# Optimization experiments

Measured on AMD Instinct MI355X. Metric: run time of the kernel, lower is better.

The kernel has to match this reference:

```python
"""One inference step of a hybrid streaming encoder trunk (DEPTH layers) for two request groups sharing the same weights.

Each layer: RMSNorm -> ONE combined input projection whose columns are partitioned among three parallel head groups
(A: Griffin RG-LRU with width-4 causal conv and GeLU gate branch, B: gated linear attention (GLA, chunked, low-rank gate),
C: Mamba-2 SSD with grouped B/C, causal conv on x/B/C, SiLU gate) -> concat -> ONE output projection -> residual;
RMSNorm -> gated MLP with causal width-3 depthwise conv on the gate branch -> residual;
per-layer input embedding p[i] projected to D_MODEL, times a sigmoid gate from the (normalised) residual -> residual.
Final RMSNorm. All mixers are per-frame causal (hence chunk-causal). No positional encoding.

Inputs: x_prompt (BATCH,SEQ,D_MODEL), x_sample (DEC_BATCH,DEC_SEQ,D_MODEL),
  state_lru_conv (DEPTH,DEC_BATCH,3,D_LRU), state_lru_h (DEPTH,DEC_BATCH,D_LRU),
  state_gla (DEPTH,DEC_BATCH,GLA_HEADS,GLA_DK,GLA_DV), state_ssd_conv (DEPTH,DEC_BATCH,3,SSD_XBC),
  state_ssd (DEPTH,DEC_BATCH,SSD_HEADS,SSD_HEAD_DIM,SSD_STATE), state_ffn_conv (DEPTH,DEC_BATCH,2,D_FF),
  p_prompt (DEPTH,BATCH,SEQ,256), p_sample (DEPTH,DEC_BATCH,DEC_SEQ,256), then weights (leading DEPTH axis).
Output tuple:
  y_prompt (BATCH,SEQ,D_MODEL), y_sample (DEC_BATCH,DEC_SEQ,D_MODEL),
  prompt states (leading DEPTH,BATCH): lru_conv (..,3,D_LRU), lru_h (..,D_LRU), gla (..,GLA_HEADS,GLA_DK,GLA_DV),
    ssd_conv (..,3,SSD_XBC), ssd (..,SSD_HEADS,SSD_HEAD_DIM,SSD_STATE), ffn_conv (..,2,D_FF),
  sample states (leading DEPTH,DEC_BATCH) in the same six layouts.
"""
import math
import jax
import jax.numpy as jnp
from jax import lax
import numpy as np

D_MODEL = 1024
BATCH = 2
SEQ = 8192
DEPTH = 2
DEC_BATCH = 8
DEC_SEQ = 64

CHUNK = 64
EPS = 1e-6
D_PLE = 256
D_FF = 3072
FFN_CONV = 3
D_LRU = 512
LRU_HEADS = 8
LRU_HEAD_DIM = D_LRU // LRU_HEADS
LRU_CONV = 4
LRU_C = 8.0
GLA_HEADS = 4
GLA_DK = 64
GLA_DV = 128
GLA_KEY = GLA_HEADS * GLA_DK
GLA_VAL = GLA_HEADS * GLA_DV
GLA_RANK = 16
GLA_TAU = 16.0
SSD_HEADS = 8
SSD_HEAD_DIM = 64
SSD_INNER = SSD_HEADS * SSD_HEAD_DIM
SSD_GROUPS = 2
SSD_STATE = 128
SSD_CONV = 4
SSD_XBC = SSD_INNER + 2 * SSD_GROUPS * SSD_STATE
D_MIX = D_LRU + GLA_VAL + SSD_INNER
IN_WIDTHS = (D_LRU, D_LRU, GLA_KEY, GLA_KEY, GLA_VAL, GLA_VAL, GLA_RANK, SSD_INNER, SSD_XBC, SSD_HEADS)
D_IN = D_LRU * 2 + GLA_KEY * 2 + GLA_VAL * 2 + GLA_RANK + SSD_INNER + SSD_XBC + SSD_HEADS


def rmsnorm(x, g):
    xf = x.astype(jnp.float32)
    y = xf * lax.rsqrt(jnp.mean(xf * xf, axis=-1, keepdims=True) + EPS)
    return (y * g.astype(jnp.float32)).astype(x.dtype)


def causal_dwconv(x, buf, w, b):
    T = x.shape[1]
    width = w.shape[0]
    xp = jnp.concatenate([buf.astype(x.dtype), x], axis=1)
    y = b
    for j in range(width):
        y = y + xp[:, j:j + T] * w[j]
    return y, xp[:, T:].astype(buf.dtype)


def _linear_combine(left, right):
    a1, b1 = left
    a2, b2 = right
    return a1 * a2, a2 * b1 + b2


def rglru_mixer(xb, gb, conv_buf, h0, conv_w, conv_b, w_r, b_r, w_i, b_i, lam):
    """Griffin recurrent block: conv -> RG-LRU, times GeLU gate branch."""
    B, T, _ = xb.shape
    f32 = jnp.float32
    xc, new_buf = causal_dwconv(xb, conv_buf, conv_w, conv_b)
    xh = xc.reshape(B, T, LRU_HEADS, LRU_HEAD_DIM)
    r = jax.nn.sigmoid((jnp.einsum('bthi,hij->bthj', xh, w_r).reshape(B, T, D_LRU) + b_r).astype(f32))
    i_g = jax.nn.sigmoid((jnp.einsum('bthi,hij->bthj', xh, w_i).reshape(B, T, D_LRU) + b_i).astype(f32))
    log_a = -LRU_C * jax.nn.softplus(-lam.astype(f32)) * r
    a = jnp.exp(log_a)
    u = jnp.sqrt(-jnp.expm1(2.0 * log_a)) * (i_g * xc.astype(f32))
    u = u.at[:, 0].add(a[:, 0] * h0.astype(f32))
    _, h = lax.associative_scan(_linear_combine, (a, u), axis=1)
    y = h * jax.nn.gelu(gb.astype(f32), approximate=True)
    return y.astype(xb.dtype), new_buf, h[:, -1].astype(h0.dtype)


def gla_mixer(q, k, v, g, lr, S0, w_lr, b_lr, norm_g):
    """Gated linear attention: S_t = diag(alpha_t) S_{t-1} + k_t^T v_t ; o_t = q_t S_t (chunked, per-token causal)."""
    B, T, _ = q.shape
    L = min(CHUNK, T)
    N = T // L
    f32 = jnp.float32
    log_alpha = jax.nn.log_sigmoid((lr @ w_lr + b_lr).astype(f32)) / GLA_TAU
    shp_k = (B, N, L, GLA_HEADS, GLA_DK)
    qc = q.astype(f32).reshape(shp_k) * (GLA_DK ** -0.5)
    kc = k.astype(f32).reshape(shp_k)
    vc = v.astype(f32).reshape(B, N, L, GLA_HEADS, GLA_DV)
    cum = jnp.cumsum(log_alpha.reshape(shp_k), axis=2)
    last = cum[:, :, -1]
    q_dec = qc * jnp.exp(cum)
    k_inv = kc * jnp.exp(-cum)
    k_end = kc * jnp.exp(last[:, :, None] - cum)
    mask = jnp.tril(jnp.ones((L, L), dtype=bool))
    scores = jnp.where(mask, jnp.einsum('bnihd,bnjhd->bnhij', q_dec, k_inv), 0.0)
    o_intra = jnp.einsum('bnhij,bnjhe->bnihe', scores, vc)
    dS = jnp.einsum('bnjhd,bnjhe->bnhde', k_end, vc)

    def step(S, inp):
        dec, ds = inp
        return dec[..., None] * S + ds, S

    S_last, S_prev = lax.scan(step, S0.astype(f32), (jnp.moveaxis(jnp.exp(last), 1, 0), jnp.moveaxis(dS, 1, 0)))
    S_prev = jnp.moveaxis(S_prev, 0, 1)
    o = o_intra + jnp.einsum('bnihd,bnhde->bnihe', q_dec, S_prev)
    o = o * lax.rsqrt(jnp.mean(o * o, axis=-1, keepdims=True) + EPS)
    o = o.reshape(B, T, GLA_VAL) * norm_g.astype(f32)
    o = o * jax.nn.silu(g.astype(f32))
    return o.astype(q.dtype), S_last.astype(S0.dtype)


def ssd_mixer(z, xbc, dt_raw, conv_buf, S0, conv_w, conv_b, dt_bias, a_log, d_skip, norm_g):
    """Mamba-2 SSD: h_t = exp(dt_t A) h_{t-1} + dt_t x_t B_t^T ; y_t = h_t C_t + D x_t (chunked, per-token causal)."""
    B, T, _ = z.shape
    L = min(CHUNK, T)
    N = T // L
    f32 = jnp.float32
    xbc_c, new_buf = causal_dwconv(xbc, conv_buf, conv_w, conv_b)
    xbc_c = jax.nn.silu(xbc_c.astype(f32))
    xs, Bm, Cm = jnp.split(xbc_c, [SSD_INNER, SSD_INNER + SSD_GROUPS * SSD_STATE], axis=-1)
    rep = SSD_HEADS // SSD_GROUPS
    xh = xs.reshape(B, N, L, SSD_HEADS, SSD_HEAD_DIM)
    Bh = jnp.repeat(Bm.reshape(B, T, SSD_GROUPS, SSD_STATE), rep, axis=2).reshape(B, N, L, SSD_HEADS, SSD_STATE)
    Ch = jnp.repeat(Cm.reshape(B, T, SSD_GROUPS, SSD_STATE), rep, axis=2).reshape(B, N, L, SSD_HEADS, SSD_STATE)
    dt = jax.nn.softplus(dt_raw.astype(f32) + dt_bias.astype(f32)).reshape(B, N, L, SSD_HEADS)
    dA = dt * -jnp.exp(a_log.astype(f32))
    cum = jnp.cumsum(dA, axis=2)
    last = cum[:, :, -1]
    cum_h = jnp.moveaxis(cum, 2, 3)
    seg = cum_h[..., :, None] - cum_h[..., None, :]
    mask = jnp.tril(jnp.ones((L, L), dtype=bool))
    decay = jnp.where(mask, jnp.exp(jnp.where(mask, seg, 0.0)), 0.0)
    scores = jnp.einsum('bnihs,bnjhs->bnhij', Ch, Bh) * decay * jnp.moveaxis(dt, 2, 3)[..., None, :]
    y = jnp.einsum('bnhij,bnjhp->bnihp', scores, xh)
    w_end = jnp.exp(last[:, :, None] - cum) * dt
    dS = jnp.einsum('bnjh,bnjhs,bnjhp->bnhps', w_end, Bh, xh)

    def step(S, inp):
        dec, ds = inp
        return dec[..., None, None] * S + ds, S

    S_last, S_prev = lax.scan(step, S0.astype(f32), (jnp.moveaxis(jnp.exp(last), 1, 0), jnp.moveaxis(dS, 1, 0)))
    S_prev = jnp.moveaxis(S_prev, 0, 1)
    y = y + jnp.einsum('bnihs,bnhps->bnihp', Ch, S_prev) * jnp.exp(cum)[..., None]
    y = y + d_skip.astype(f32)[:, None] * xh
    y = y.reshape(B, T, SSD_INNER) * jax.nn.silu(z.astype(f32))
    y = rmsnorm(y, norm_g)
    return y.astype(z.dtype), new_buf, S_last.astype(S0.dtype)


def conv_ffn(xn, buf, w_gate, w_up, conv_w, conv_b, w_down):
    """Gated MLP with causal depthwise conv (width 3) on the gate branch before GeLU."""
    g, new_buf = causal_dwconv(xn @ w_gate, buf, conv_w, conv_b)
    return (jax.nn.gelu(g, approximate=True) * (xn @ w_up)) @ w_down, new_buf


def run_trunk(x, p, lru_conv, lru_h, gla_S, ssd_conv, ssd_S, ffn_conv, weights):
    (norm_mix, w_in, lru_conv_w, lru_conv_b, lru_w_r, lru_b_r, lru_w_i, lru_b_i, lru_lambda,
     gla_w_lr, gla_b_lr, gla_norm, ssd_conv_w, ssd_conv_b, ssd_dt_bias, ssd_a_log, ssd_d, ssd_norm,
     w_out, norm_ffn, ffn_w_gate, ffn_w_up, ffn_conv_w, ffn_conv_b, ffn_w_down,
     norm_ple, ple_w_gate, ple_w_proj, norm_final) = weights
    offsets = np.cumsum(IN_WIDTHS)[:-1].tolist()
    n_lc, n_lh, n_gs, n_sc, n_ss, n_fc = [], [], [], [], [], []
    for i in range(DEPTH):
        xn = rmsnorm(x, norm_mix[i])
        (a_x, a_g, b_q, b_k, b_v, b_g, b_lr, c_z, c_xbc, c_dt) = jnp.split(xn @ w_in[i], offsets, axis=-1)
        ya, nbuf_a, nh_a = rglru_mixer(a_x, a_g, lru_conv[i], lru_h[i], lru_conv_w[i], lru_conv_b[i],
                                       lru_w_r[i], lru_b_r[i], lru_w_i[i], lru_b_i[i], lru_lambda[i])
        yb, nS_b = gla_mixer(b_q, b_k, b_v, b_g, b_lr, gla_S[i], gla_w_lr[i], gla_b_lr[i], gla_norm[i])
        yc, nbuf_c, nS_c = ssd_mixer(c_z, c_xbc, c_dt, ssd_conv[i], ssd_S[i], ssd_conv_w[i], ssd_conv_b[i],
                                     ssd_dt_bias[i], ssd_a_log[i], ssd_d[i], ssd_norm[i])
        x = x + jnp.concatenate([ya, yb, yc], axis=-1) @ w_out[i]
        f, nbuf_f = conv_ffn(rmsnorm(x, norm_ffn[i]), ffn_conv[i], ffn_w_gate[i], ffn_w_up[i],
                             ffn_conv_w[i], ffn_conv_b[i], ffn_w_down[i])
        x = x + f
        gate = jax.nn.sigmoid(rmsnorm(x, norm_ple[i]) @ ple_w_gate[i])
        x = x + gate * (p[i] @ ple_w_proj[i])
        n_lc.append(nbuf_a)
        n_lh.append(nh_a)
        n_gs.append(nS_b)
        n_sc.append(nbuf_c)
        n_ss.append(nS_c)
        n_fc.append(nbuf_f)
    y = rmsnorm(x, norm_final)
    return (y, jnp.stack(n_lc), jnp.stack(n_lh), jnp.stack(n_gs), jnp.stack(n_sc), jnp.stack(n_ss), jnp.stack(n_fc))


def setup_inputs(seed: int = 0) -> dict:
    key = jax.random.key(seed)
    keys = jax.random.split(key, 48)
    counter = [0]

    def nk():
        counter[0] += 1
        return keys[counter[0] - 1]

    def normal(shape, scale):
        return jax.random.normal(nk(), shape, jnp.float32) * scale

    def gain(shape):
        return 1.0 + normal(shape, 0.02)

    a_pow = jax.random.uniform(nk(), (DEPTH, D_LRU), jnp.float32, 0.9, 0.999)
    sig = a_pow ** (1.0 / LRU_C)
    dt0 = jnp.exp(jax.random.uniform(nk(), (DEPTH, SSD_HEADS), jnp.float32, math.log(1e-3), math.log(1e-1)))
    return {
        "x_prompt": normal((BATCH, SEQ, D_MODEL), 1.0),
        "x_sample": normal((DEC_BATCH, DEC_SEQ, D_MODEL), 1.0),
        "state_lru_conv": normal((DEPTH, DEC_BATCH, LRU_CONV - 1, D_LRU), 1.0),
        "state_lru_h": normal((DEPTH, DEC_BATCH, D_LRU), 0.5),
        "state_gla": normal((DEPTH, DEC_BATCH, GLA_HEADS, GLA_DK, GLA_DV), 0.1),
        "state_ssd_conv": normal((DEPTH, DEC_BATCH, SSD_CONV - 1, SSD_XBC), 1.0),
        "state_ssd": normal((DEPTH, DEC_BATCH, SSD_HEADS, SSD_HEAD_DIM, SSD_STATE), 0.1),
        "state_ffn_conv": normal((DEPTH, DEC_BATCH, FFN_CONV - 1, D_FF), 1.0),
        "p_prompt": normal((DEPTH, BATCH, SEQ, D_PLE), 1.0),
        "p_sample": normal((DEPTH, DEC_BATCH, DEC_SEQ, D_PLE), 1.0),
        "norm_mix": gain((DEPTH, D_MODEL)),
        "w_in": normal((DEPTH, D_MODEL, D_IN), D_MODEL ** -0.5),
        "lru_conv_w": normal((DEPTH, LRU_CONV, D_LRU), LRU_CONV ** -0.5),
        "lru_conv_b": normal((DEPTH, D_LRU), 0.01),
        "lru_w_r": normal((DEPTH, LRU_HEADS, LRU_HEAD_DIM, LRU_HEAD_DIM), LRU_HEAD_DIM ** -0.5),
        "lru_b_r": normal((DEPTH, D_LRU), 0.01),
        "lru_w_i": normal((DEPTH, LRU_HEADS, LRU_HEAD_DIM, LRU_HEAD_DIM), LRU_HEAD_DIM ** -0.5),
        "lru_b_i": normal((DEPTH, D_LRU), 0.01),
        "lru_lambda": jnp.log(sig) - jnp.log1p(-sig),
        "gla_w_lr": normal((DEPTH, GLA_RANK, GLA_KEY), GLA_RANK ** -0.5),
        "gla_b_lr": normal((DEPTH, GLA_KEY), 0.1),
        "gla_norm": gain((DEPTH, GLA_VAL)),
        "ssd_conv_w": normal((DEPTH, SSD_CONV, SSD_XBC), SSD_CONV ** -0.5),
        "ssd_conv_b": normal((DEPTH, SSD_XBC), 0.01),
        "ssd_dt_bias": dt0 + jnp.log(-jnp.expm1(-dt0)),
        "ssd_a_log": jnp.log(jax.random.uniform(nk(), (DEPTH, SSD_HEADS), jnp.float32, 1.0, 16.0)),
        "ssd_d": gain((DEPTH, SSD_HEADS)),
        "ssd_norm": gain((DEPTH, SSD_INNER)),
        "w_out": normal((DEPTH, D_MIX, D_MODEL), D_MIX ** -0.5),
        "norm_ffn": gain((DEPTH, D_MODEL)),
        "ffn_w_gate": normal((DEPTH, D_MODEL, D_FF), D_MODEL ** -0.5),
        "ffn_w_up": normal((DEPTH, D_MODEL, D_FF), D_MODEL ** -0.5),
        "ffn_conv_w": normal((DEPTH, FFN_CONV, D_FF), FFN_CONV ** -0.5),
        "ffn_conv_b": normal((DEPTH, D_FF), 0.01),
        "ffn_w_down": normal((DEPTH, D_FF, D_MODEL), D_FF ** -0.5),
        "norm_ple": gain((DEPTH, D_MODEL)),
        "ple_w_gate": normal((DEPTH, D_MODEL, D_MODEL), D_MODEL ** -0.5),
        "ple_w_proj": normal((DEPTH, D_PLE, D_MODEL), D_PLE ** -0.5),
        "norm_final": gain((D_MODEL,)),
    }


def reference(x_prompt, x_sample, state_lru_conv, state_lru_h, state_gla, state_ssd_conv, state_ssd, state_ffn_conv,
              p_prompt, p_sample, norm_mix, w_in, lru_conv_w, lru_conv_b, lru_w_r, lru_b_r, lru_w_i, lru_b_i,
              lru_lambda, gla_w_lr, gla_b_lr, gla_norm, ssd_conv_w, ssd_conv_b, ssd_dt_bias, ssd_a_log, ssd_d,
              ssd_norm, w_out, norm_ffn, ffn_w_gate, ffn_w_up, ffn_conv_w, ffn_conv_b, ffn_w_down, norm_ple,
              ple_w_gate, ple_w_proj, norm_final):
    weights = (norm_mix, w_in, lru_conv_w, lru_conv_b, lru_w_r, lru_b_r, lru_w_i, lru_b_i, lru_lambda,
               gla_w_lr, gla_b_lr, gla_norm, ssd_conv_w, ssd_conv_b, ssd_dt_bias, ssd_a_log, ssd_d, ssd_norm,
               w_out, norm_ffn, ffn_w_gate, ffn_w_up, ffn_conv_w, ffn_conv_b, ffn_w_down,
               norm_ple, ple_w_gate, ple_w_proj, norm_final)
    bp = x_prompt.shape[0]
    dt = x_prompt.dtype
    (y_prompt, p_lru_conv, p_lru_h, p_gla, p_ssd_conv, p_ssd, p_ffn_conv) = run_trunk(
        x_prompt, p_prompt,
        jnp.zeros((DEPTH, bp, LRU_CONV - 1, D_LRU), dt),
        jnp.zeros((DEPTH, bp, D_LRU), dt),
        jnp.zeros((DEPTH, bp, GLA_HEADS, GLA_DK, GLA_DV), dt),
        jnp.zeros((DEPTH, bp, SSD_CONV - 1, SSD_XBC), dt),
        jnp.zeros((DEPTH, bp, SSD_HEADS, SSD_HEAD_DIM, SSD_STATE), dt),
        jnp.zeros((DEPTH, bp, FFN_CONV - 1, D_FF), dt),
        weights)
    (y_sample, s_lru_conv, s_lru_h, s_gla, s_ssd_conv, s_ssd, s_ffn_conv) = run_trunk(
        x_sample, p_sample, state_lru_conv, state_lru_h, state_gla, state_ssd_conv, state_ssd, state_ffn_conv,
        weights)
    return (y_prompt, y_sample, p_lru_conv, p_lru_h, p_gla, p_ssd_conv, p_ssd, p_ffn_conv,
            s_lru_conv, s_lru_h, s_gla, s_ssd_conv, s_ssd, s_ffn_conv)
```

## Files before the change

kernel.hip:

```cpp
#include <hip/hip_runtime.h>
#include <cstdio>
#include <cstdint>

#define DI __device__ __forceinline__
#define LAS __attribute__((address_space(3)))
typedef unsigned short bf16_t;
typedef short bf16x8 __attribute__((ext_vector_type(8)));
typedef short s16x4 __attribute__((ext_vector_type(4)));
typedef float f32x4 __attribute__((ext_vector_type(4)));
typedef float f32x2 __attribute__((ext_vector_type(2)));
typedef unsigned u32x4 __attribute__((ext_vector_type(4)));
typedef unsigned u32x2 __attribute__((ext_vector_type(2)));

#ifndef MK_PER_PHASE
#define MK_PER_PHASE 0
#endif

constexpr int DEPTH = 2, D = 1024, MP = 16384, MS = 512, M = MP + MS;
constexpr int DIN = 4120, DINP = 4352, DFF = 3072, DMIX = 1536, DPLE = 256;
constexpr int NCH = M / 64;
constexpr float EPS = 1e-6f;
constexpr int PC_AX = 0, PC_BQ = 512, PC_BK = 768, PC_BV = 1024, PC_BLR = 1536, PC_XBC = 1552, PC_DT = 2576, PC_PAD = 2584, PC_Y = 2816, PC_AG = 2816, PC_BG = 3328, PC_CZ = 3840;

enum { I_XP = 0, I_XS, I_SLC, I_SLH, I_SG, I_SSC, I_SS, I_SFC, I_PP, I_PS, I_NMIX, I_WIN, I_LCW, I_LCB, I_LWR, I_LBR, I_LWI, I_LBI, I_LAM, I_GWLR, I_GBLR, I_GNORM,
       I_SCW, I_SCB, I_SDTB, I_SALOG, I_SD, I_SNORM, I_WOUT, I_NFFN, I_WG, I_WU, I_FCW, I_FCB, I_WD, I_NPLE, I_PWG, I_PWP, I_NFIN, N_IN };
constexpr size_t O_Y = 0;
constexpr size_t O_PLC = (size_t)M * D;
constexpr size_t O_PLH = O_PLC + 2 * 2 * 3 * 512;
constexpr size_t O_PG = O_PLH + 2 * 2 * 512;
constexpr size_t O_PSC = O_PG + 2 * 2 * 4 * 64 * 128;
constexpr size_t O_PS = O_PSC + 2 * 2 * 3 * 1024;
constexpr size_t O_PFC = O_PS + 2 * 2 * 8 * 64 * 128;
constexpr size_t O_SLC = O_PFC + 2 * 2 * 2 * 3072;
constexpr size_t O_SLH = O_SLC + 2 * 8 * 3 * 512;
constexpr size_t O_SG = O_SLH + 2 * 8 * 512;
constexpr size_t O_SSC = O_SG + 2 * 8 * 4 * 64 * 128;
constexpr size_t O_SS = O_SSC + 2 * 8 * 3 * 1024;
constexpr size_t O_SFC = O_SS + 2 * 8 * 8 * 64 * 128;
constexpr size_t O_END = O_SFC + 2 * 8 * 2 * 3072;

constexpr size_t MiB = 1u << 20;
constexpr size_t al4k(size_t x) { return (x + 4095) & ~(size_t)4095; }
constexpr int XB_PAD = 256;
constexpr int XB_ROWS = XB_PAD + M + 128;
constexpr size_t WS_CTL = 0, CTL_ZERO_BYTES = 64 * 1024;
constexpr size_t WS_WIN = al4k(WS_CTL + CTL_ZERO_BYTES);
constexpr size_t WS_WOUT = al4k(WS_WIN + (size_t)DINP * D * 2);
constexpr size_t WS_WGU = al4k(WS_WOUT + (size_t)D * DMIX * 2);
constexpr size_t WS_WD = al4k(WS_WGU + (size_t)2 * DFF * D * 2);
constexpr size_t WS_WPG = al4k(WS_WD + (size_t)D * DFF * 2);
constexpr size_t WS_WPP = al4k(WS_WPG + (size_t)D * D * 2);
constexpr size_t WS_LRUW = al4k(WS_WPP + (size_t)D * DPLE * 2);
constexpr size_t WS_RSS = al4k(WS_LRUW + (size_t)DEPTH * 2 * 8 * 4096 * 2);
constexpr size_t WS_RSSN = al4k(WS_RSS + (size_t)XB_ROWS * 64);
constexpr size_t WS_PSS = al4k(WS_RSSN + (size_t)XB_ROWS * 64);
constexpr size_t WS_LRUS = al4k(WS_PSS + (size_t)M * 64);
constexpr size_t WS_DEC = al4k(WS_LRUS + (size_t)3 * NCH * 512 * 4);
constexpr size_t WS_PB = al4k(WS_DEC + (size_t)(64 * 4 * 64 + 64 * 8) * 4);
constexpr size_t WS_XB = al4k(WS_PB + (size_t)M * DPLE * 2);
constexpr size_t WS_DS = al4k(WS_XB + (size_t)XB_ROWS * D * 2);
constexpr size_t WS_XBN = WS_DS;
constexpr size_t WS_R = al4k(WS_DS + (size_t)M * D * 2);
constexpr size_t WS_PPO = WS_R + 100 * MiB;
constexpr size_t WS_END = WS_R + (size_t)M * DINP * 2;
static_assert(WS_END <= 256 * MiB, "workspace");
static_assert((size_t)64 * 12 * 8192 * 4 <= (size_t)M * D * 2, "DS fits the XBN slot");
static_assert((size_t)M * DFF * 2 <= 100 * MiB && WS_PPO + (size_t)M * D * 2 <= WS_END, "overlay");

DI float bf2f(bf16_t b) { return __uint_as_float(((unsigned)b) << 16); }
DI unsigned f2bf(float f) { unsigned u = __float_as_uint(f); return (u + 0x7fffu + ((u >> 16) & 1u)) >> 16; }
DI unsigned pk2(float lo, float hi) { return f2bf(lo) | (f2bf(hi) << 16); }
DI float sigm(float x) { return __builtin_amdgcn_rcpf(1.f + __expf(-x)); }
DI float silu_f(float x) { return x * __builtin_amdgcn_rcpf(1.f + __expf(-x)); }
DI float gelu_t(float x) { const float u = 1.5957691216f * (x + 0.044715f * x * x * x); return x * __builtin_amdgcn_rcpf(1.f + __expf(-u)); }
DI float softplus_f(float x) { return fmaxf(x, 0.f) + log1pf(__expf(-fabsf(x))); }
DI float logsig_f(float x) { return fminf(x, 0.f) - log1pf(__expf(-fabsf(x))); }
DI void unpack8(const u32x4 v, float (&o)[8]) {
#pragma unroll
    for (int i = 0; i < 4; ++i) { o[2 * i] = __uint_as_float(v[i] << 16); o[2 * i + 1] = __uint_as_float(v[i] & 0xffff0000u); }
}
DI u32x4 pack8(const float (&o)[8]) { u32x4 r; r.x = pk2(o[0], o[1]); r.y = pk2(o[2], o[3]); r.z = pk2(o[4], o[5]); r.w = pk2(o[6], o[7]); return r; }
DI int lane_id() { int l; asm volatile("v_mbcnt_lo_u32_b32 %0, -1, 0\n\tv_mbcnt_hi_u32_b32 %0, -1, %0" : "=v"(l)); return l; }
#define LDS_WAIT() asm volatile("s_waitcnt lgkmcnt(0)" ::: "memory")
#define VM_WAIT() asm volatile("s_waitcnt vmcnt(0)" ::: "memory")

namespace pg8 {
constexpr int BM = 256, BK = 64, HALF = 128, HTB = HALF * BK * 2, STAGE_BYTES = 8 * HTB, NXCD = 8, WGM = 8;
__host__ __device__ __forceinline__ int lds_byte(int r, int c) { const int st = (r >> 4) * 2 + (c >> 5), rr = r & 15, cc = c & 31, ob = rr * 64 + cc * 2; return st * 1024 + (ob ^ (((ob >> 9) & 1) << 5)); }
__host__ __device__ __forceinline__ void stage_rc(int b, int& R, int& C) { const int st = b / 1024, sb = b % 1024, swz = sb ^ (((sb >> 9) & 1) << 5); R = (st >> 1) * 16 + swz / 64; C = (st & 1) * 32 + (swz % 64) / 2; }
__host__ __device__ __forceinline__ int perm32(int rho) { const int n = rho >> 4, i = rho & 15; return 8 * (i >> 2) + 4 * n + (i & 3); }

struct Unit { int pm, pn, arow; };
struct Gemm { const bf16_t* A; const bf16_t* Bt; int lda, ldb, K; };

struct StaticOrder {
    int nM, nN, nwg, G, c, shifted;
    __device__ void init(int nM_, int nN_, int G_, int c_, int shifted_) { nM = nM_; nN = nN_; nwg = nM * nN; G = G_; c = c_; shifted = shifted_; }
    __device__ bool next(int i, Unit& u) const {
        const long L = (long)i * G + c; if (L >= nwg) return false;
        int wgid = (int)L; { const int q = nwg / NXCD, r = nwg % NXCD, xcd = wgid % NXCD, off = wgid / NXCD; wgid = (xcd < r ? xcd * (q + 1) : r * (q + 1) + (xcd - r) * q) + off; }
        const int nig = WGM * nN, gid = wgid / nig, fm = gid * WGM, gsz = (nM - fm) < WGM ? (nM - fm) : WGM;
        u.pm = fm + ((wgid % nig) % gsz); u.pn = (wgid % nig) / gsz; u.arow = shifted ? 254 * u.pm - 2 : 256 * u.pm; return true;
    }
};
DI unsigned cvt_pk_bf16(float lo, float hi) { unsigned r; asm volatile("v_cvt_pk_bf16_f32 %0, %1, %2" : "=v"(r) : "v"(lo), "v"(hi)); return r; }

template <class Epi, class Sched>
DI void gemm_phase(LAS unsigned char* lds, const Gemm g, const Sched& S, const Epi& E, int wid) {
    const int lane = lane_id(), tid = wid * 64 + lane, wr = wid >> 2, wc = wid & 3, fr = lane & 15, fq = lane >> 4;
    const int K = g.K, nt = K / BK;
    unsigned voffA[2], voffB[2];
#pragma unroll
    for (int i = 0; i < 2; ++i) { int R, C; stage_rc(tid * 16 + i * 8192, R, C); const int Rb = Epi::PERM ? ((R & ~31) + perm32(R & 31)) : R;
        voffA[i] = (unsigned)(R * g.lda + C) * 2u; voffB[i] = (unsigned)(Rb * g.ldb + C) * 2u; }
    const size_t kstep = (size_t)(BK * 2);
    const size_t hstepA = (size_t)HALF * g.lda * 2, hstepB = (size_t)HALF * g.ldb * 2;
    const unsigned ldsw = (unsigned)wid * 1024u;
    const int aoff = lds_byte(wr * 64 + fr, fq * 8), boff = lds_byte(wc * 32 + fr, fq * 8);
#define PG8_SA(b, h) (((b) * 2 + (h)) * HTB)
#define PG8_SB(b, h) ((4 + (b) * 2 + (h)) * HTB)
#define PG8_STAGE(bufoff, gbase, voff) do { _Pragma("unroll") for (int _i = 0; _i < 2; ++_i) \
        __builtin_amdgcn_global_load_lds((const unsigned*)((const char*)(gbase) + (voff)[_i]), (LAS unsigned*)(lds + (bufoff) + ldsw + _i * 8192), 16, 0, 0); } while (0)
#define PG8_LDA(dst, b, h) do { _Pragma("unroll") for (int m = 0; m < 4; ++m) _Pragma("unroll") for (int k = 0; k < 2; ++k) dst[m][k] = *(const LAS bf16x8*)(lds + PG8_SA(b, h) + aoff + m * 2048 + k * 1024); } while (0)
#define PG8_LDB(dst, b, h) do { _Pragma("unroll") for (int n = 0; n < 2; ++n) _Pragma("unroll") for (int k = 0; k < 2; ++k) dst[n][k] = *(const LAS bf16x8*)(lds + PG8_SB(b, h) + boff + n * 2048 + k * 1024); } while (0)
#define PG8_MMA(ai, bj, At, Bt) do { __builtin_amdgcn_s_setprio(1); _Pragma("unroll") for (int m = 0; m < 4; ++m) _Pragma("unroll") for (int n = 0; n < 2; ++n) _Pragma("unroll") for (int k = 0; k < 2; ++k) \
        acc[ai][bj][m][n] = __builtin_amdgcn_mfma_f32_16x16x32_bf16(Bt[n][k], At[m][k], acc[ai][bj][m][n], 0, 0, 0); __builtin_amdgcn_s_setprio(0); } while (0)
#define PG8_WAIT_V(n) asm volatile("s_waitcnt vmcnt(" #n ")" ::: "memory")
#define PG8_WAIT_L(n) asm volatile("s_waitcnt lgkmcnt(" #n ")" ::: "memory")
#define PG8_BAR __builtin_amdgcn_s_barrier()
#define PG8_SCHED __builtin_amdgcn_sched_barrier(0)
    Unit cur, nxt; int ui = 0;
    if (!S.next(0, cur)) return;
    f32x4 acc[2][2][4][2];
#pragma unroll
    for (int a = 0; a < 2; ++a)
#pragma unroll
        for (int b = 0; b < 2; ++b)
#pragma unroll
            for (int m = 0; m < 4; ++m)
#pragma unroll
                for (int n = 0; n < 2; ++n) acc[a][b][m][n] = (f32x4){0.f, 0.f, 0.f, 0.f};
    bf16x8 At[4][2], B0[2][2], B1[2][2];
    const char* cA = (const char*)g.A + (long)cur.arow * g.lda * 2; const char* cB = (const char*)g.Bt + (size_t)cur.pn * 256 * g.ldb * 2;
    PG8_STAGE(PG8_SB(0, 0), cB, voffB); PG8_STAGE(PG8_SB(0, 1), cB + hstepB, voffB); PG8_STAGE(PG8_SA(0, 0), cA, voffA); PG8_STAGE(PG8_SA(0, 1), cA + hstepA, voffA);
    if (wr == 1) PG8_BAR;
    PG8_WAIT_V(2); PG8_BAR;
    PG8_STAGE(PG8_SB(1, 0), cB + kstep, voffB); PG8_STAGE(PG8_SA(1, 0), cA + kstep, voffA); PG8_STAGE(PG8_SB(1, 1), cB + hstepB + kstep, voffB);
    PG8_WAIT_V(6); PG8_BAR;
    for (;;) {
        const bool has_next = S.next(ui + 1, nxt);
        const char* nA = has_next ? (const char*)g.A + (long)nxt.arow * g.lda * 2 : cA; const char* nB = has_next ? (const char*)g.Bt + (size_t)nxt.pn * 256 * g.ldb * 2 : cB;
#pragma unroll 1
        for (int t = 0; t < nt; t += 2) {
            const bool last = (t == nt - 2);
            const char* a1 = cA + (size_t)(t + 1) * kstep;
            const char* a2 = last ? nA : cA + (size_t)(t + 2) * kstep; const char* b2 = last ? nB : cB + (size_t)(t + 2) * kstep;
            const char* a3 = a2 + kstep; const char* b3 = b2 + kstep;
            PG8_LDB(B0, 0, 0); PG8_LDB(B1, 0, 1); PG8_SCHED; PG8_LDA(At, 0, 0); PG8_STAGE(PG8_SA(1, 1), a1 + hstepA, voffA);
            PG8_WAIT_V(8); PG8_WAIT_L(0); PG8_BAR; PG8_MMA(0, 0, At, B0); PG8_MMA(0, 1, At, B1); PG8_BAR; PG8_SCHED;
            PG8_LDA(At, 0, 1); PG8_STAGE(PG8_SB(0, 0), b2, voffB); PG8_STAGE(PG8_SB(0, 1), b2 + hstepB, voffB); PG8_STAGE(PG8_SA(0, 0), a2, voffA);
            PG8_WAIT_V(8); PG8_WAIT_L(0); PG8_BAR; PG8_MMA(1, 0, At, B0); PG8_MMA(1, 1, At, B1); PG8_BAR; PG8_SCHED;
            PG8_LDB(B0, 1, 0); PG8_LDB(B1, 1, 1); PG8_SCHED; PG8_LDA(At, 1, 0); PG8_STAGE(PG8_SA(0, 1), a2 + hstepA, voffA);
            PG8_WAIT_V(8); PG8_WAIT_L(0); PG8_BAR; PG8_MMA(0, 0, At, B0); PG8_MMA(0, 1, At, B1); PG8_BAR; PG8_SCHED;
            PG8_LDA(At, 1, 1); PG8_STAGE(PG8_SB(1, 0), b3, voffB); PG8_STAGE(PG8_SB(1, 1), b3 + hstepB, voffB); PG8_STAGE(PG8_SA(1, 0), a3, voffA);
            PG8_WAIT_V(8); PG8_WAIT_L(0); PG8_BAR; PG8_MMA(1, 0, At, B0); PG8_MMA(1, 1, At, B1); PG8_BAR; PG8_SCHED;
        }
        if (wr == 0) PG8_BAR;
        { const int l2 = lane_id(); E(acc, cur, wr, wc, l2 & 15, l2 >> 4, lds); }
        if (!has_next) break;
#pragma unroll
        for (int a = 0; a < 2; ++a)
#pragma unroll
            for (int b = 0; b < 2; ++b)
#pragma unroll
                for (int m = 0; m < 4; ++m)
#pragma unroll
                    for (int n = 0; n < 2; ++n) acc[a][b][m][n] = (f32x4){0.f, 0.f, 0.f, 0.f};
        cur = nxt; cA = nA; cB = nB; ++ui;
        if (wr == 1) PG8_BAR;
    }
    PG8_WAIT_V(0);
    PG8_BAR;
#undef PG8_SA
#undef PG8_SB
#undef PG8_STAGE
#undef PG8_LDA
#undef PG8_LDB
#undef PG8_MMA
#undef PG8_WAIT_V
#undef PG8_WAIT_L
#undef PG8_BAR
#undef PG8_SCHED
}
}

#define XB_TMO      128
#define XB_XCNT(j)  (256  + 64 * (j))
#define XB_XSUB(j)  (1280 + 64 * (j))
#define XB_XGEN(j)  (2304 + 64 * (j))
#define XB_TOP      3328
#define XB_TOPGEN   3392
#define XCD_BAR_WORDS 3456
#define XB_SPIN_CAP (1u << 18)
DI unsigned xb_ld(unsigned* p)              { return __hip_atomic_load(p, __ATOMIC_RELAXED, __HIP_MEMORY_SCOPE_AGENT); }
DI unsigned xb_add(unsigned* p, unsigned v) { return __hip_atomic_fetch_add(p, v, __ATOMIC_RELAXED, __HIP_MEMORY_SCOPE_AGENT); }
DI unsigned xb_xcc_id() { return (unsigned)__builtin_amdgcn_s_getreg((3 << 11) | 20) & 0xFu; }
#define XB_SPIN(cond, bar) do { unsigned _sp = 0; while (cond) { __builtin_amdgcn_s_sleep(1); \
    if ((++_sp & 255u) == 0u) { if (xb_ld(&(bar)[XB_TMO])) break; if (_sp > XB_SPIN_CAP) { atomicAdd(&(bar)[XB_TMO], 1u); break; } } } } while (0)
struct XcdBarrier { unsigned* bar; unsigned x; volatile LAS unsigned* st; };
DI XcdBarrier xcd_barrier_post(unsigned* bar, volatile LAS unsigned* st, bool t0) {
    XcdBarrier b; b.bar = bar; b.x = xb_xcc_id(); b.st = st;
    if (t0) (void)xb_add(&bar[XB_XCNT(b.x)], 1u);
    return b;
}
DI void xcd_barrier_complete(unsigned* bar, unsigned x, unsigned& nloc, unsigned& nx) {
    const unsigned G = gridDim.x * gridDim.y * gridDim.z;
    unsigned sum, cnt, mine, sp = 0u;
    for (;;) {
        sum = 0u; cnt = 0u; mine = 0u;
#pragma unroll
        for (unsigned j = 0; j < 16; ++j) { const unsigned c = xb_ld(&bar[XB_XCNT(j)]); sum += c; cnt += (c > 0u) ? 1u : 0u; mine = (j == x) ? c : mine; }
        if (sum == G) break;
        __builtin_amdgcn_s_sleep(1);
        if ((++sp & 255u) == 0u) { if (xb_ld(&bar[XB_TMO])) break; if (sp > XB_SPIN_CAP) { atomicAdd(&bar[XB_TMO], 1u); break; } }
    }
    nloc = mine > 0u ? mine : 1u; nx = cnt > 0u ? cnt : 1u;
}
DI void xcd_barrier(const XcdBarrier& b, bool t0) {
    asm volatile("s_waitcnt vmcnt(0)" ::: "memory");
    __syncthreads();
    if (t0) {
        unsigned* bar = b.bar;
        __builtin_amdgcn_s_waitcnt(0);
        unsigned nloc = b.st[0], nx = b.st[1];
        if (nloc == 0u) { xcd_barrier_complete(bar, b.x, nloc, nx); b.st[0] = nloc; b.st[1] = nx; }
        const unsigned old = xb_add(&bar[XB_XSUB(b.x)], 1u);
        const unsigned gen = old / nloc;
        if (old + 1u == (gen + 1u) * nloc) {
            __builtin_amdgcn_fence(__ATOMIC_RELEASE, "agent");
            asm volatile("s_waitcnt vmcnt(0)" ::: "memory");
            const unsigned og = xb_add(&bar[XB_TOP], 1u);
            const unsigned tg = og / nx;
            if (og + 1u == (tg + 1u) * nx) xb_add(&bar[XB_TOPGEN], 1u);
            else XB_SPIN(xb_ld(&bar[XB_TOPGEN]) == tg, bar);
            __builtin_amdgcn_fence(__ATOMIC_ACQUIRE, "agent");
            xb_add(&bar[XB_XGEN(b.x)], 1u);
            asm volatile("s_waitcnt vmcnt(0)" ::: "memory");
        } else {
            XB_SPIN(xb_ld(&bar[XB_XGEN(b.x)]) == gen, bar);
            __builtin_amdgcn_fence(__ATOMIC_ACQUIRE, "agent");
            asm volatile("s_waitcnt vmcnt(0)" ::: "memory");
        }
    }
    __syncthreads();
}

constexpr int NWAVES = 8;
constexpr int RING_BYTES = 131072;
constexpr int XG_OFF = RING_BYTES;
constexpr int MISC_OFF = RING_BYTES + 8192;
constexpr int LDS_BYTES = 147456;

struct Args { const float* in[N_IN]; float* out; unsigned char* ws; int ph_lo, ph_hi, use_bar, pad; };

struct Ctx {
    LAS unsigned char* lds;
    const float* const* in; float* out; unsigned char* ws;
    int tid, lane, wave, G, vcu;
};
#define OPAQUE_CTX(C) do { asm volatile("" : "+v"((C).tid), "+v"((C).lane)); asm volatile("" : "+s"((C).wave), "+s"((C).vcu)); } while (0)
DI bf16_t* wsb(const Ctx& F, size_t off) { return (bf16_t*)(F.ws + off); }
DI float* wsf(const Ctx& F, size_t off) { return (float*)(F.ws + off); }

DI bool chunk_first(int c) { return c == 0 || c == 128 || c >= 256; }
DI bool chunk_last(int c) { return c == 127 || c >= 255; }
DI int chunk_seq(int c) { return c < 128 ? 0 : (c < 256 ? 1 : c - 254); }
DI float* st_out(const Ctx& F, size_t offp, size_t offs, int layer, int seq, int per) {
    return seq < 2 ? F.out + offp + (size_t)(layer * 2 + seq) * per : F.out + offs + (size_t)(layer * 8 + (seq - 2)) * per;
}

DI float wave_sum(float v) {
#pragma unroll
    for (int o = 1; o < 64; o <<= 1) v += __shfl_xor(v, o);
    return v;
}
DI int win_dst(int n) {
    if (n < 512) return PC_AX + n;
    if (n < 1024) return PC_AG + (n - 512);
    if (n < 1280) return PC_BQ + (n - 1024);
    if (n < 1536) return PC_BK + (n - 1280);
    if (n < 2048) return PC_BV + (n - 1536);
    if (n < 2560) return PC_BG + (n - 2048);
    if (n < 2576) return PC_BLR + (n - 2560);
    if (n < 3088) return PC_CZ + (n - 2576);
    if (n < 4112) return PC_XBC + (n - 3088);
    return PC_DT + (n - 4112);
}
DI int map_row(int mode, int n) {
    if (mode == 1) return win_dst(n);
    if (mode == 2) return 256 * (n >> 7) + (n & 127);
    if (mode == 3) return 256 * (n >> 7) + 128 + (n & 127);
    return n;
}
DI void tr_item(const float* W, int K, int N, bf16_t* WT, int mode, const float* g, LAS float* scr, int item, int lane) {
    const int nblk = (N + 31) / 32, kb = item / nblk, nb = item % nblk, k0 = 64 * kb, n0 = 32 * nb;
#pragma unroll 8
    for (int i = 0; i < 32; ++i) { const int kk = 2 * i + (lane >> 5), n = n0 + (lane & 31); float v = n < N ? W[(size_t)(k0 + kk) * N + n] : 0.f; if (g) v *= g[k0 + kk]; scr[kk * 33 + (lane & 31)] = v; }
    LDS_WAIT();
    const int c = lane & 7;
#pragma unroll
    for (int j = 0; j < 4; ++j) { const int n = (lane >> 3) + 8 * j; const LAS float* s = scr + (8 * c) * 33 + n;
        u32x4 o; o.x = pk2(s[0 * 33], s[1 * 33]); o.y = pk2(s[2 * 33], s[3 * 33]); o.z = pk2(s[4 * 33], s[5 * 33]); o.w = pk2(s[6 * 33], s[7 * 33]);
        if (n0 + n < N) *(u32x4*)(WT + (size_t)map_row(mode, n0 + n) * K + k0 + 8 * c) = o; }
    LDS_WAIT();
}
DI void convert_set(const Ctx& F, int layer, int which) {
    LAS float* scr = (LAS float*)(F.lds + F.wave * 16384);
    const int gw = F.vcu * NWAVES + F.wave, NGW = F.G * NWAVES;
    int base = 0;
#define CONV_MAT(cond, Wp, K_, N_, WTp, mode_, gp) if (cond) { const int ni = ((K_) / 64) * (((N_) + 31) / 32); \
        for (int it = gw - base; it < ni; it += NGW) { if (it >= 0) tr_item(Wp, K_, N_, WTp, mode_, gp, scr, it, F.lane); } base = (base + ni) % NGW; }
    CONV_MAT(which & 1, F.in[I_WIN] + (size_t)layer * D * DIN, D, DIN, wsb(F, WS_WIN), 1, F.in[I_NMIX] + layer * D)
    CONV_MAT(which & 2, F.in[I_WOUT] + (size_t)layer * DMIX * D, DMIX, D, wsb(F, WS_WOUT), 0, (const float*)nullptr)
    CONV_MAT(which & 4, F.in[I_WG] + (size_t)layer * D * DFF, D, DFF, wsb(F, WS_WGU), 2, F.in[I_NFFN] + layer * D)
    CONV_MAT(which & 4, F.in[I_WU] + (size_t)layer * D * DFF, D, DFF, wsb(F, WS_WGU), 3, F.in[I_NFFN] + layer * D)
    CONV_MAT(which & 8, F.in[I_WD] + (size_t)layer * DFF * D, DFF, D, wsb(F, WS_WD), 0, (const float*)nullptr)
    CONV_MAT(which & 16, F.in[I_PWG] + (size_t)layer * D * D, D, D, wsb(F, WS_WPG), 0, F.in[I_NPLE] + layer * D)
    CONV_MAT(which & 32, F.in[I_PWP] + (size_t)layer * DPLE * D, DPLE, D, wsb(F, WS_WPP), 0, (const float*)nullptr)
    if (which & 128) {
        for (int it = gw; it < DEPTH * 2 * 8 * 2; it += NGW) { const int mat = it >> 1, sub = it & 1, l = mat >> 4, ri = (mat >> 3) & 1, h = mat & 7;
            tr_item(F.in[ri ? I_LWI : I_LWR] + (size_t)(l * 8 + h) * 4096, 64, 64, wsb(F, WS_LRUW) + (size_t)((l * 2 + ri) * 8 + h) * 4096, 0, nullptr, scr, sub, F.lane); }
    }
#undef CONV_MAT
    if (which & 1) {
        u32x4* z = (u32x4*)(wsb(F, WS_WIN) + (size_t)PC_PAD * D); const int n16 = (PC_Y - PC_PAD) * D * 2 / 16;
        u32x4 zv = (u32x4){0u, 0u, 0u, 0u}; asm volatile("" : "+v"(zv));
        for (int i = blockIdx.x * 512 + F.tid; i < n16; i += F.G * 512) z[i] = zv;
    }
    if (which & 64) {
        const float* pp = F.in[I_PP] + (size_t)layer * MP * DPLE; const float* ps = F.in[I_PS] + (size_t)layer * MS * DPLE; bf16_t* pb = wsb(F, WS_PB);
        const int n8 = M * DPLE / 8;
        for (int i = blockIdx.x * 512 + F.tid; i < n8; i += F.G * 512) { const size_t e = (size_t)i * 8; const float* src = e < (size_t)MP * DPLE ? pp + e : ps + (e - (size_t)MP * DPLE);
            const f32x4 a = *(const f32x4*)src, b = *(const f32x4*)(src + 4); u32x4 o; o.x = pk2(a.x, a.y); o.y = pk2(a.z, a.w); o.z = pk2(b.x, b.y); o.w = pk2(b.z, b.w); *(u32x4*)(pb + e) = o; }
    }
}
DI void p0_rows(const Ctx& F) {
    const int gw = F.vcu * NWAVES + F.wave, NGW = F.G * NWAVES;
    bf16_t* xb = wsb(F, WS_XBN); float* rss = wsf(F, WS_RSSN) + (size_t)XB_PAD * 16;
    for (int m = gw; m < M; m += NGW) {
        const float* xr = m < MP ? F.in[I_XP] + (size_t)m * D : F.in[I_XS] + (size_t)(m - MP) * D;
        const f32x4* x4 = (const f32x4*)xr + F.lane; f32x4 v[4]; float s = 0.f;
#pragma unroll
        for (int j = 0; j < 4; ++j) { v[j] = x4[64 * j]; s += (v[j].x * v[j].x + v[j].y * v[j].y) + (v[j].z * v[j].z + v[j].w * v[j].w); }
        s = wave_sum(s);
        u32x2* o8 = (u32x2*)(xb + (size_t)m * D) + F.lane;
#pragma unroll
        for (int j = 0; j < 4; ++j) { u32x2 w; w.x = pk2(v[j].x, v[j].y); w.y = pk2(v[j].z, v[j].w); o8[64 * j] = w; }
        if (F.lane < 16) rss[(size_t)m * 16 + F.lane] = F.lane == 0 ? s : 0.f;
    }
}

DI float row_rstd(const float* rss, long row) {
    const f32x4* p = (const f32x4*)(rss + row * 16); const f32x4 a = p[0], b = p[1], c = p[2], d = p[3];
    const float s = ((a.x + a.y) + (a.z + a.w)) + ((b.x + b.y) + (b.z + b.w)) + ((c.x + c.y) + (c.z + c.w)) + ((d.x + d.y) + (d.z + d.w));
    return rsqrtf(fmaxf(s, 0.f) * (1.f / D) + EPS);
}
DI float row_rstd_q(const float* rss, long row, int fq) {
    const f32x4 a = *(const f32x4*)(rss + row * 16 + 4 * fq); float s = (a.x + a.y) + (a.z + a.w);
    s += __shfl_xor(s, 16); s += __shfl_xor(s, 32);
    return rsqrtf(fmaxf(s, 0.f) * (1.f / D) + EPS);
}
struct EpiProj {
    static constexpr bool PERM = true;
    bf16_t* O; const float* rss;
    DI void operator()(const f32x4 (&acc)[2][2][4][2], const pg8::Unit& u, int wr, int wc, int fr_, int fq_, LAS unsigned char*) const {
        int fr = fr_, fq = fq_; asm volatile("" : "+v"(fr), "+v"(fq));
        const int row0 = u.arow + wr * 64 + fr, col0 = u.pn * 256 + wc * 32 + 8 * fq;
#pragma unroll
        for (int ai = 0; ai < 2; ++ai)
#pragma unroll
            for (int m = 0; m < 4; ++m) { const int r = row0 + ai * 128 + m * 16; const float rs = row_rstd_q(rss, r, fq); bf16_t* rowp = O + (size_t)r * DINP + col0;
#pragma unroll
                for (int bj = 0; bj < 2; ++bj) { const f32x4 v0 = acc[ai][bj][m][0] * rs, v1 = acc[ai][bj][m][1] * rs;
                    u32x4 w; w.x = pg8::cvt_pk_bf16(v0[0], v0[1]); w.y = pg8::cvt_pk_bf16(v0[2], v0[3]); w.z = pg8::cvt_pk_bf16(v1[0], v1[1]); w.w = pg8::cvt_pk_bf16(v1[2], v1[3]);
                    *(u32x4*)(rowp + bj * 128) = w; } }
    }
};
struct EpiRes {
    static constexpr bool PERM = false;
    const float* xin_p; const float* xin_s; float* xout; bf16_t* xb; float* rss;
    DI void operator()(const f32x4 (&acc)[2][2][4][2], const pg8::Unit& u, int wr, int wc, int fr_, int fq_, LAS unsigned char*) const {
        int fr = fr_, fq = fq_; asm volatile("" : "+v"(fr), "+v"(fq));
        const int row0 = u.arow + wr * 64 + fr, col0 = u.pn * 256 + wc * 32 + 4 * fq;
#pragma unroll
        for (int ai = 0; ai < 2; ++ai)
#pragma unroll
            for (int m = 0; m < 4; ++m) { const int r = row0 + ai * 128 + m * 16; const size_t off = (size_t)r * D + col0;
                const float* xi = r < MP ? xin_p + off : xin_s + (off - (size_t)MP * D);
                float ss = 0.f;
#pragma unroll
                for (int bj = 0; bj < 2; ++bj)
#pragma unroll
                    for (int n = 0; n < 2; ++n) { const int co = bj * 128 + n * 16;
                        const f32x4 xn = *(const f32x4*)(xi + co) + acc[ai][bj][m][n]; *(f32x4*)(xout + off + co) = xn;
                        u32x2 w; w.x = pg8::cvt_pk_bf16(xn[0], xn[1]); w.y = pg8::cvt_pk_bf16(xn[2], xn[3]); *(u32x2*)(xb + off + co) = w;
                        ss += (xn[0] * xn[0] + xn[1] * xn[1]) + (xn[2] * xn[2] + xn[3] * xn[3]); }
                ss += __shfl_xor(ss, 16); ss += __shfl_xor(ss, 32);
                if (fq == 0) rss[(size_t)r * 16 + u.pn * 4 + wc] = ss;
                asm volatile("" ::: "memory"); }
    }
};
struct EpiPle {
    static constexpr bool PERM = false;
    const float* xin; float* xout; bf16_t* xb; const float* rss_in; float* rss_out; const bf16_t* pp;
    DI void operator()(const f32x4 (&acc)[2][2][4][2], const pg8::Unit& u, int wr, int wc, int fr_, int fq_, LAS unsigned char*) const {
        int fr = fr_, fq = fq_; asm volatile("" : "+v"(fr), "+v"(fq));
        const int row0 = u.arow + wr * 64 + fr, col0 = u.pn * 256 + wc * 32 + 4 * fq;
#pragma unroll
        for (int ai = 0; ai < 2; ++ai)
#pragma unroll
            for (int m = 0; m < 4; ++m) { const int r = row0 + ai * 128 + m * 16; const size_t off = (size_t)r * D + col0;
                const float rs = row_rstd_q(rss_in, r, fq); float ss = 0.f;
#pragma unroll
                for (int bj = 0; bj < 2; ++bj)
#pragma unroll
                    for (int n = 0; n < 2; ++n) { const int co = bj * 128 + n * 16; f32x4 f = acc[ai][bj][m][n];
                        const u32x2 pw = *(const u32x2*)(pp + off + co);
                        f[0] = sigm(f[0] * rs) * __uint_as_float(pw.x << 16); f[1] = sigm(f[1] * rs) * __uint_as_float(pw.x & 0xffff0000u);
                        f[2] = sigm(f[2] * rs) * __uint_as_float(pw.y << 16); f[3] = sigm(f[3] * rs) * __uint_as_float(pw.y & 0xffff0000u);
                        const f32x4 xn = *(const f32x4*)(xin + off + co) + f; *(f32x4*)(xout + off + co) = xn;
                        u32x2 w; w.x = pg8::cvt_pk_bf16(xn[0], xn[1]); w.y = pg8::cvt_pk_bf16(xn[2], xn[3]); *(u32x2*)(xb + off + co) = w;
                        ss += (xn[0] * xn[0] + xn[1] * xn[1]) + (xn[2] * xn[2] + xn[3] * xn[3]); }
                ss += __shfl_xor(ss, 16); ss += __shfl_xor(ss, 32);
                if (fq == 0) rss_out[(size_t)r * 16 + u.pn * 4 + wc] = ss;
                asm volatile("" ::: "memory"); }
    }
};
struct EpiPP {
    static constexpr bool PERM = false;
    bf16_t* pp;
    DI void operator()(const f32x4 (&acc)[2][2][4][2], const pg8::Unit& u, int wr, int wc, int fr_, int fq_, LAS unsigned char*) const {
        int fr = fr_, fq = fq_; asm volatile("" : "+v"(fr), "+v"(fq));
        const int row0 = u.arow + wr * 64 + fr, col0 = u.pn * 256 + wc * 32 + 4 * fq;
#pragma unroll
        for (int ai = 0; ai < 2; ++ai)
#pragma unroll
            for (int m = 0; m < 4; ++m) { const size_t off = (size_t)(row0 + ai * 128 + m * 16) * D + col0;
#pragma unroll
                for (int bj = 0; bj < 2; ++bj)
#pragma unroll
                    for (int n = 0; n < 2; ++n) { const f32x4 f = acc[ai][bj][m][n]; u32x2 w; w.x = pg8::cvt_pk_bf16(f[0], f[1]); w.y = pg8::cvt_pk_bf16(f[2], f[3]); *(u32x2*)(pp + off + bj * 128 + n * 16) = w; } }
    }
};
struct EpiFfn {
    static constexpr bool PERM = true;
    bf16_t* H; const float* rss; const float* cw; const float* cb; const float* st_in; float* st_p; float* st_s;
    DI void operator()(f32x4 (&acc)[2][2][4][2], const pg8::Unit& u, int wr, int wc, int fr_, int fq_, LAS unsigned char* lds) const {
        int fr = fr_, fq = fq_; asm volatile("" : "+v"(fr), "+v"(fq));
        const int lane = fr + 16 * fq;
        const int gc0 = u.pn * 128 + wc * 32 + 8 * fq;
        LAS float* XG = (LAS float*)(lds + XG_OFF);
#pragma unroll
        for (int ai = 0; ai < 2; ++ai)
#pragma unroll
            for (int m = 0; m < 4; ++m) { const float rs = row_rstd_q(rss, (long)u.arow + ai * 128 + wr * 64 + m * 16 + fr, fq);
#pragma unroll
                for (int bj = 0; bj < 2; ++bj)
#pragma unroll
                    for (int n = 0; n < 2; ++n) acc[ai][bj][m][n] *= rs;
                asm volatile("" : "+v"(acc[ai][0][m][0]), "+v"(acc[ai][0][m][1]), "+v"(acc[ai][1][m][0]), "+v"(acc[ai][1][m][1]) :: "memory"); }
        if (fr >= 14) {
#pragma unroll
            for (int ai = 0; ai < 2; ++ai)
#pragma unroll
                for (int n = 0; n < 2; ++n) *(LAS f32x4*)(XG + ((2 * ai + wr) * 2 + (fr - 14)) * 128 + wc * 32 + 8 * fq + 4 * n) = acc[ai][0][3][n];
        }
        LDS_WAIT(); __builtin_amdgcn_s_barrier(); asm volatile("" ::: "memory");
        const int src1 = (lane & 48) | ((fr + 15) & 15), src2 = (lane & 48) | ((fr + 14) & 15);
#pragma unroll
        for (int n = 0; n < 2; ++n) {
            const int gc = gc0 + 4 * n;
            const f32x4 w0 = *(const f32x4*)(cw + gc), w1 = *(const f32x4*)(cw + DFF + gc), w2 = *(const f32x4*)(cw + 2 * DFF + gc), bb = *(const f32x4*)(cb + gc);
#pragma unroll
            for (int ai = 0; ai < 2; ++ai) {
                f32x4 pr1, pr2;
                const int pb = 2 * ai + wr - 1;
                if (pb >= 0) { pr1 = *(const LAS f32x4*)(XG + (pb * 2 + 1) * 128 + wc * 32 + 8 * fq + 4 * n);
                               pr2 = *(const LAS f32x4*)(XG + (pb * 2 + (fr & 1)) * 128 + wc * 32 + 8 * fq + 4 * n); }
                else { pr1 = (f32x4){0.f, 0.f, 0.f, 0.f}; pr2 = pr1; }
#pragma unroll
                for (int m = 0; m < 4; ++m) {
                    const int j = ai * 128 + wr * 64 + m * 16 + fr; const long r = (long)u.arow + j;
                    int t, seq; if (r < MP) { t = (int)r & 8191; seq = (int)(r >> 13); } else { t = (int)(r - MP) & 63; seq = 2 + (int)((r - MP) >> 6); }
                    const int T = r < MP ? 8192 : 64;
                    const bool valid = j >= 2 && r < M;
                    const f32x4 cur = acc[ai][0][m][n]; f32x4 r1, r2;
#pragma unroll
                    for (int i = 0; i < 4; ++i) { r1[i] = __shfl(cur[i], src1); r2[i] = __shfl(cur[i], src2); }
                    f32x4 p1 = fr >= 1 ? r1 : pr1, p2 = fr >= 2 ? r2 : pr2;
                    pr1 = r1; pr2 = r2;
                    if (valid && t < 2) {
                        const f32x4 z = (f32x4){0.f, 0.f, 0.f, 0.f}; f32x4 s0 = z, s1 = z;
                        if (seq >= 2) { const float* sp = st_in + (size_t)(seq - 2) * 2 * DFF + gc; s0 = *(const f32x4*)sp; s1 = *(const f32x4*)(sp + DFF); }
                        if (t == 0) { p1 = s1; p2 = s0; } else { p2 = s1; }
                    }
                    const f32x4 gpre = bb + w0 * p2 + w1 * p1 + w2 * cur; const f32x4 up = acc[ai][1][m][n];
                    const float h0 = gelu_t(gpre[0]) * up[0], h1 = gelu_t(gpre[1]) * up[1], h2 = gelu_t(gpre[2]) * up[2], h3 = gelu_t(gpre[3]) * up[3];
                    if (valid) { u32x2 hw; hw.x = pg8::cvt_pk_bf16(h0, h1); hw.y = pg8::cvt_pk_bf16(h2, h3); *(u32x2*)(H + (size_t)r * DFF + gc) = hw;
                        if (t >= T - 2) { float* so = (seq < 2 ? st_p + (size_t)seq * 2 * DFF : st_s + (size_t)(seq - 2) * 2 * DFF) + (size_t)(t - (T - 2)) * DFF + gc; *(f32x4*)so = cur; } }
                    asm volatile("" ::: "memory");
                }
            }
        }
    }
};

DI bf16x8 frag_row(const LAS unsigned char* img, int pitch, int row0, int k0, int lane) {
    return *(const LAS bf16x8*)(img + (row0 + (lane & 15)) * pitch + (k0 + 8 * (lane >> 4)) * 2);
}
DI bf16x8 frag_tr(const LAS unsigned char* img, int pitch, int k0, int n0, int lane) {
    const int g = lane >> 4, i = lane & 15, q = i >> 2, p = i & 3;
    const LAS unsigned char* a = img + (k0 + 8 * g + q) * pitch + (n0 + 4 * p) * 2;
    const s16x4 lo = __builtin_amdgcn_ds_read_tr16_b64_v4i16((LAS s16x4*)a);
    const s16x4 hi = __builtin_amdgcn_ds_read_tr16_b64_v4i16((LAS s16x4*)(a + 4 * pitch));
    return __builtin_shufflevector(lo, hi, 0, 1, 2, 3, 4, 5, 6, 7);
}
#define MFMA16(a, b, c) __builtin_amdgcn_mfma_f32_16x16x32_bf16((a), (b), (c), 0, 0, 0)
DI void st_bf16(LAS unsigned char* img, int pitch, int row, int col, float v) { *(LAS bf16_t*)(img + row * pitch + col * 2) = (bf16_t)f2bf(v); }
DI float ld_bf16(const LAS unsigned char* img, int pitch, int row, int col) { return bf2f(*(const LAS bf16_t*)(img + row * pitch + col * 2)); }

template <bool SSD> struct LAT {
    static constexpr int DA = SSD ? 128 : 64, DB = SSD ? 64 : 128;
    static constexpr int PA = (DA + 8) * 2, PV = (DB + 8) * 2, PPI = 144, PS = (DB + 8) * 2;
    static constexpr int O_QD = 0, O_KI = O_QD + 64 * PA, O_KE = O_KI + 64 * PA, O_VV = O_KE + 64 * PA, O_P = O_VV + 64 * PV, O_SB = O_P + 64 * PPI, O_TAB = O_SB + DA * PS;
    static constexpr int NT_O = DB / 32;
};
template <bool SSD> DI void la_mt_nt(int T, int& mt, int& nt) { if (SSD) { mt = T >> 2; nt = T & 3; } else { mt = T >> 3; nt = T & 7; } }

template <bool SSD> DI void la_state_update(LAS unsigned char* lds, f32x4 (&S)[4], int w, int lane) {
    typedef LAT<SSD> L; const LAS float* tab = (const LAS float*)(lds + L::O_TAB); const int q = lane >> 4;
#pragma unroll
    for (int x = 0; x < 4; ++x) { int mt, nt; la_mt_nt<SSD>(4 * w + x, mt, nt);
        if (SSD) { const float d = tab[256]; S[x] *= d; }
        else {
#pragma unroll
            for (int r = 0; r < 4; ++r) S[x][r] *= tab[1536 + 16 * mt + 4 * q + r]; }
#pragma unroll
        for (int ks = 0; ks < 2; ++ks) { const bf16x8 a = frag_tr(lds + L::O_KE, L::PA, 32 * ks, 16 * mt, lane); const bf16x8 b = frag_tr(lds + L::O_VV, L::PV, 32 * ks, 16 * nt, lane); S[x] = MFMA16(a, b, S[x]); }
    }
}
template <bool SSD> DI void la_write_sb(LAS unsigned char* lds, const f32x4 (&S)[4], int w, int lane) {
    typedef LAT<SSD> L; const int q = lane >> 4, c = lane & 15;
#pragma unroll
    for (int x = 0; x < 4; ++x) { int mt, nt; la_mt_nt<SSD>(4 * w + x, mt, nt);
#pragma unroll
        for (int r = 0; r < 4; ++r) st_bf16(lds + L::O_SB, L::PS, 16 * mt + 4 * q + r, 16 * nt + c, S[x][r]); }
}
template <bool SSD> DI void la_compute_p(LAS unsigned char* lds, int w, int lane) {
    typedef LAT<SSD> L; const LAS float* tab = (const LAS float*)(lds + L::O_TAB); const int q = lane >> 4, c = lane & 15, mt = w >> 1;
#pragma unroll
    for (int x = 0; x < 2; ++x) { const int nt = (w & 1) * 2 + x; f32x4 acc = {0.f, 0.f, 0.f, 0.f};
#pragma unroll
        for (int ks = 0; ks < L::DA / 32; ++ks) { const bf16x8 a = frag_row(lds + L::O_QD, L::PA, 16 * mt, 32 * ks, lane); const bf16x8 b = frag_row(lds + L::O_KI, L::PA, 16 * nt, 32 * ks, lane); acc = MFMA16(a, b, acc); }
        const int j = 16 * nt + c;
#pragma unroll
        for (int r = 0; r < 4; ++r) { const int i = 16 * mt + 4 * q + r; float v = acc[r];
            if (SSD) v *= __expf(tab[64 + i] - tab[64 + j]) * tab[j];
            v = (j > i) ? 0.f : v; st_bf16(lds + L::O_P, L::PPI, i, j, v); }
    }
}
template <bool SSD> DI void la_compute_out(LAS unsigned char* lds, f32x4 (&o1)[LAT<SSD>::NT_O], f32x4 (&o2)[LAT<SSD>::NT_O], int w, int lane) {
    typedef LAT<SSD> L; const int mt = w >> 1;
#pragma unroll
    for (int x = 0; x < L::NT_O; ++x) { const int nt = (w & 1) * L::NT_O + x; f32x4 a1 = {0.f, 0.f, 0.f, 0.f}, a2 = {0.f, 0.f, 0.f, 0.f};
#pragma unroll
        for (int ks = 0; ks < 2; ++ks) { const bf16x8 a = frag_row(lds + L::O_P, L::PPI, 16 * mt, 32 * ks, lane); const bf16x8 b = frag_tr(lds + L::O_VV, L::PV, 32 * ks, 16 * nt, lane); a1 = MFMA16(a, b, a1); }
#pragma unroll
        for (int ks = 0; ks < L::DA / 32; ++ks) { const bf16x8 a = frag_row(lds + L::O_QD, L::PA, 16 * mt, 32 * ks, lane); const bf16x8 b = frag_tr(lds + L::O_SB, L::PS, 32 * ks, 16 * nt, lane); a2 = MFMA16(a, b, a2); }
        o1[x] = a1; o2[x] = a2; }
}
DI void la_store_ds(float* ds, const f32x4 (&S)[4], int w, int lane) {
#pragma unroll
    for (int x = 0; x < 4; ++x)
#pragma unroll
        for (int r = 0; r < 4; ++r) ds[((4 * w + x) * 4 + r) * 64 + lane] = S[x][r];
}
DI void la_load_ds(const float* ds, f32x4 (&S)[4], int w, int lane) {
#pragma unroll
    for (int x = 0; x < 4; ++x)
#pragma unroll
        for (int r = 0; r < 4; ++r) S[x][r] = ds[((4 * w + x) * 4 + r) * 64 + lane];
}

struct GlaCoef { float wlr[16]; float blr; };
DI float gla_stage(const Ctx& F, int layer, int h, int chunk, const GlaCoef& cf) {
    typedef LAT<false> L; LAS unsigned char* lds = F.lds; LAS float* tab = (LAS float*)(lds + L::O_TAB);
    const bf16_t* proj = wsb(F, WS_R); const int row0 = 64 * chunk, d = F.lane, w = F.wave;
    if (F.tid < 128) { const int t = F.tid >> 1, half = F.tid & 1; const u32x4 v = *(const u32x4*)(proj + (size_t)(row0 + t) * DINP + PC_BLR + 8 * half); float f[8]; unpack8(v, f);
#pragma unroll
        for (int i = 0; i < 8; ++i) tab[t * 16 + 8 * half + i] = f[i]; }
#pragma unroll
    for (int i = 0; i < 2; ++i) { const int idx = F.tid + 512 * i, t = idx >> 4, c16 = idx & 15;
        *(LAS u32x4*)(lds + L::O_VV + t * L::PV + c16 * 16) = *(const u32x4*)(proj + (size_t)(row0 + t) * DINP + PC_BV + 128 * h + 8 * c16); }
    float qv[8], kv[8];
#pragma unroll
    for (int i = 0; i < 8; ++i) { const size_t ro = (size_t)(row0 + 8 * w + i) * DINP; qv[i] = bf2f(proj[ro + PC_BQ + 64 * h + d]); kv[i] = bf2f(proj[ro + PC_BK + 64 * h + d]); }
    __syncthreads();
    float pre[8]; float run = 0.f;
#pragma unroll
    for (int i = 0; i < 8; ++i) { const int t = 8 * w + i; float z = cf.blr;
#pragma unroll
        for (int r = 0; r < 16; ++r) z += tab[t * 16 + r] * cf.wlr[r];
        run += logsig_f(z) * (1.f / 16.f); pre[i] = run; }
    tab[1024 + w * 64 + d] = run;
    __syncthreads();
    float off = 0.f, last = 0.f;
#pragma unroll
    for (int ww = 0; ww < 8; ++ww) { const float tv = tab[1024 + ww * 64 + d]; last += tv; if (ww < w) off += tv; }
#pragma unroll
    for (int i = 0; i < 8; ++i) { const int t = 8 * w + i; const float cum = off + pre[i];
        st_bf16(lds + L::O_QD, L::PA, t, d, qv[i] * 0.125f * __expf(cum)); st_bf16(lds + L::O_KI, L::PA, t, d, kv[i] * __expf(-cum)); st_bf16(lds + L::O_KE, L::PA, t, d, kv[i] * __expf(last - cum)); }
    if (w == 0) tab[1536 + d] = __expf(last);
    __syncthreads();
    return last;
}
DI float ssd_stage(const Ctx& F, int layer, int h, int chunk) {
    typedef LAT<true> L; LAS unsigned char* lds = F.lds; LAS float* tab = (LAS float*)(lds + L::O_TAB);
    const bf16_t* proj = wsb(F, WS_R); const int row0 = 64 * chunk, g = h >> 2; const bool first = chunk_first(chunk);
    float xr[11][8]; int cidx = 0, rg = 0, ch = 0;
    if (F.tid < 320) { cidx = F.tid % 40; rg = F.tid / 40;
        ch = cidx < 8 ? 64 * h + 8 * cidx : (cidx < 24 ? 512 + 128 * g + 8 * (cidx - 8) : 768 + 128 * g + 8 * (cidx - 24));
#pragma unroll
        for (int i = 0; i < 11; ++i) { const int tt = 8 * rg - 3 + i;
            if (tt >= 0 || !first) { const u32x4 v = *(const u32x4*)(proj + (size_t)(row0 + tt) * DINP + PC_XBC + ch); unpack8(v, xr[i]); }
            else if (chunk >= 256) { const float* sp = F.in[I_SSC] + ((size_t)(layer * 8 + (chunk - 256)) * 3 + (tt + 3)) * 1024 + ch; const f32x4 a = *(const f32x4*)sp, b = *(const f32x4*)(sp + 4);
                xr[i][0] = a.x; xr[i][1] = a.y; xr[i][2] = a.z; xr[i][3] = a.w; xr[i][4] = b.x; xr[i][5] = b.y; xr[i][6] = b.z; xr[i][7] = b.w; }
            else {
#pragma unroll
                for (int e = 0; e < 8; ++e) xr[i][e] = 0.f; }
        }
    }
    float last = 0.f;
    if (F.wave == 0) { const int t = F.lane; const float dtraw = bf2f(proj[(size_t)(row0 + t) * DINP + PC_DT + h]);
        const float dt = softplus_f(dtraw + F.in[I_SDTB][layer * 8 + h]); float cum = -dt * __expf(F.in[I_SALOG][layer * 8 + h]);
#pragma unroll
        for (int o = 1; o < 64; o <<= 1) { const float v = __shfl_up(cum, o); if (t >= o) cum += v; }
        last = __shfl(cum, 63);
        tab[t] = dt; tab[64 + t] = cum; tab[128 + t] = __expf(last - cum) * dt; tab[192 + t] = __expf(cum); if (t == 0) tab[256] = __expf(last); }
    __syncthreads();
    if (F.tid < 320) {
        const float* cwp = F.in[I_SCW] + (size_t)layer * 4 * 1024 + ch; const float* cbp = F.in[I_SCB] + layer * 1024 + ch;
        float wv[4][8], bv[8];
#pragma unroll
        for (int j = 0; j < 4; ++j) { const f32x4 a = *(const f32x4*)(cwp + j * 1024), b = *(const f32x4*)(cwp + j * 1024 + 4); wv[j][0] = a.x; wv[j][1] = a.y; wv[j][2] = a.z; wv[j][3] = a.w; wv[j][4] = b.x; wv[j][5] = b.y; wv[j][6] = b.z; wv[j][7] = b.w; }
        { const f32x4 a = *(const f32x4*)cbp, b = *(const f32x4*)(cbp + 4); bv[0] = a.x; bv[1] = a.y; bv[2] = a.z; bv[3] = a.w; bv[4] = b.x; bv[5] = b.y; bv[6] = b.z; bv[7] = b.w; }
#pragma unroll
        for (int r = 0; r < 8; ++r) { const int t = 8 * rg + r; float o[8];
#pragma unroll
            for (int e = 0; e < 8; ++e) { float v = bv[e];
#pragma unroll
                for (int j = 0; j < 4; ++j) v += wv[j][e] * xr[r + j][e];
                o[e] = silu_f(v); }
            if (cidx < 8) *(LAS u32x4*)(lds + L::O_VV + t * L::PV + cidx * 16) = pack8(o);
            else if (cidx < 24) { *(LAS u32x4*)(lds + L::O_KI + t * L::PA + (cidx - 8) * 16) = pack8(o); const float we = tab[128 + t];
#pragma unroll
                for (int e = 0; e < 8; ++e) o[e] *= we;
                *(LAS u32x4*)(lds + L::O_KE + t * L::PA + (cidx - 8) * 16) = pack8(o); }
            else *(LAS u32x4*)(lds + L::O_QD + t * L::PA + (cidx - 24) * 16) = pack8(o);
        }
    }
    __syncthreads();
    return last;
}

template <bool SSD> DI void la_pass_a(const Ctx& F0, int layer, int panel, int h) {
    Ctx F = F0; OPAQUE_CTX(F);
    LAS unsigned char* lds = F.lds; const int w = F.wave, lane = F.lane;
    f32x4 S[4];
#pragma unroll
    for (int x = 0; x < 4; ++x) S[x] = (f32x4){0.f, 0.f, 0.f, 0.f};
    GlaCoef cf; if (!SSD) {
#pragma unroll
        for (int r = 0; r < 16; ++r) cf.wlr[r] = F.in[I_GWLR][(size_t)(layer * 16 + r) * 256 + 64 * h + lane];
        cf.blr = F.in[I_GBLR][layer * 256 + 64 * h + lane]; }
    float lastsum = 0.f;
    const Ctx Fp = F;
#pragma unroll 1
    for (int cc = 0; cc < 4; ++cc) { const int chunk = 4 * panel + cc;
        Ctx F = Fp; { unsigned z_ = 0; asm volatile("" : "+s"(z_)); F.lds = Fp.lds + z_; } LAS unsigned char* lds = F.lds;
        float last; if (SSD) last = ssd_stage(F, layer, h, chunk); else last = gla_stage(F, layer, h, chunk, cf);
        lastsum += last;
        la_state_update<SSD>(lds, S, w, lane);
        __syncthreads();
    }
    const int hh = SSD ? 4 + h : h;
    la_store_ds(wsf(F, WS_DS) + ((size_t)panel * 12 + hh) * 8192, S, w, lane);
    float* dec = wsf(F, WS_DEC);
    if (w == 0) { if (SSD) { if (lane == 0) dec[64 * 4 * 64 + panel * 8 + h] = __expf(lastsum); } else dec[(panel * 4 + h) * 64 + lane] = __expf(lastsum); }
}

template <bool SSD> DI void la_pass_c(const Ctx& F0, int layer, int c0, int nc, int h) {
    Ctx F = F0; OPAQUE_CTX(F);
    typedef LAT<SSD> L; LAS unsigned char* lds = F.lds; LAS float* tab = (LAS float*)(lds + L::O_TAB); const int w = F.wave, lane = F.lane, q = lane >> 4, c = lane & 15, mt = w >> 1;
    bf16_t* proj = wsb(F, WS_R);
    f32x4 S[4];
    GlaCoef cf; if (!SSD) {
#pragma unroll
        for (int r = 0; r < 16; ++r) cf.wlr[r] = F.in[I_GWLR][(size_t)(layer * 16 + r) * 256 + 64 * h + lane];
        cf.blr = F.in[I_GBLR][layer * 256 + 64 * h + lane]; }
    const int hh = SSD ? 4 + h : h;
    const Ctx Fp = F;
#pragma unroll 1
    for (int cc = 0; cc < nc; ++cc) { const int chunk = c0 + cc, row0 = 64 * chunk;
        Ctx F = Fp; { unsigned z_ = 0; asm volatile("" : "+s"(z_)); F.lds = Fp.lds + z_; } LAS unsigned char* lds = F.lds; LAS float* tab = (LAS float*)(lds + L::O_TAB);
        if (cc == 0 || chunk_first(chunk)) {
            if (chunk < 256) la_load_ds(wsf(F, WS_DS) + ((size_t)(chunk >> 2) * 12 + hh) * 8192, S, w, lane);
            else { const int b = chunk - 256;
#pragma unroll
                for (int x = 0; x < 4; ++x) { int smt, snt; la_mt_nt<SSD>(4 * w + x, smt, snt);
                    if (SSD) { const float* sp = F.in[I_SS] + ((size_t)((layer * 8 + b) * 8 + h) * 64 + 16 * snt + c) * 128 + 16 * smt + 4 * q; S[x] = *(const f32x4*)sp; }
                    else { const float* sp = F.in[I_SG] + ((size_t)((layer * 8 + b) * 4 + h) * 64 + 16 * smt + 4 * q) * 128 + 16 * snt + c;
#pragma unroll
                        for (int r = 0; r < 4; ++r) S[x][r] = sp[r * 128]; } } }
            la_write_sb<SSD>(lds, S, w, lane);
        }
        if (SSD) ssd_stage(F, layer, h, chunk); else gla_stage(F, layer, h, chunk, cf);
        la_compute_p<SSD>(lds, w, lane);
        __syncthreads();
        f32x4 o1[L::NT_O], o2[L::NT_O];
        la_compute_out<SSD>(lds, o1, o2, w, lane);
        la_state_update<SSD>(lds, S, w, lane);
        if (SSD) {
            const float Dh = F.in[I_SD][layer * 8 + h]; float ss[4] = {0.f, 0.f, 0.f, 0.f};
#pragma unroll
            for (int x = 0; x < L::NT_O; ++x) { const int p = 16 * ((w & 1) * L::NT_O + x) + c;
#pragma unroll
                for (int r = 0; r < 4; ++r) { const int i = 16 * mt + 4 * q + r; const float y = o1[x][r] + tab[192 + i] * o2[x][r] + Dh * ld_bf16(lds + L::O_VV, L::PV, i, p);
                    bf16_t* zp = proj + (size_t)(row0 + i) * DINP + PC_CZ + 64 * h + p; const float yg = y * silu_f(bf2f(*zp)); *zp = (bf16_t)f2bf(yg); ss[r] += yg * yg; } }
#pragma unroll
            for (int r = 0; r < 4; ++r) { float s = ss[r]; s += __shfl_xor(s, 1); s += __shfl_xor(s, 2); s += __shfl_xor(s, 4); s += __shfl_xor(s, 8);
                if (c == 0) wsf(F, WS_PSS)[(size_t)(row0 + 16 * mt + 4 * q + r) * 16 + 2 * h + (w & 1)] = s; }
            __syncthreads();
        } else {
            float ss[4] = {0.f, 0.f, 0.f, 0.f};
#pragma unroll
            for (int x = 0; x < L::NT_O; ++x) { o1[x] += o2[x];
#pragma unroll
                for (int r = 0; r < 4; ++r) ss[r] += o1[x][r] * o1[x][r]; }
#pragma unroll
            for (int r = 0; r < 4; ++r) { float s = ss[r]; s += __shfl_xor(s, 1); s += __shfl_xor(s, 2); s += __shfl_xor(s, 4); s += __shfl_xor(s, 8);
                if (c == 0) tab[1600 + (16 * mt + 4 * q + r) * 2 + (w & 1)] = s; }
            __syncthreads();
#pragma unroll
            for (int r = 0; r < 4; ++r) { const int i = 16 * mt + 4 * q + r; const float rstd = rsqrtf((tab[1600 + 2 * i] + tab[1600 + 2 * i + 1]) * (1.f / 128.f) + EPS);
#pragma unroll
                for (int x = 0; x < L::NT_O; ++x) { const int e = 16 * ((w & 1) * L::NT_O + x) + c; bf16_t* gp = proj + (size_t)(row0 + i) * DINP + PC_BG + 128 * h + e;
                    const float y = o1[x][r] * rstd * F.in[I_GNORM][layer * 512 + 128 * h + e] * silu_f(bf2f(*gp)); *gp = (bf16_t)f2bf(y); } }
        }
        if (chunk_last(chunk)) { const int seq = chunk_seq(chunk);
            if (SSD) { float* so = st_out(F, O_PS, O_SS, layer, seq, 8 * 64 * 128) + (size_t)h * 64 * 128;
#pragma unroll
                for (int x = 0; x < 4; ++x) { int smt, snt; la_mt_nt<SSD>(4 * w + x, smt, snt); *(f32x4*)(so + (size_t)(16 * snt + c) * 128 + 16 * smt + 4 * q) = S[x]; } }
            else { float* so = st_out(F, O_PG, O_SG, layer, seq, 4 * 64 * 128) + (size_t)h * 64 * 128;
#pragma unroll
                for (int x = 0; x < 4; ++x) { int smt, snt; la_mt_nt<SSD>(4 * w + x, smt, snt);
#pragma unroll
                    for (int r = 0; r < 4; ++r) so[(size_t)(16 * smt + 4 * q + r) * 128 + 16 * snt + c] = S[x][r]; } }
        } else if (cc + 1 < nc) la_write_sb<SSD>(lds, S, w, lane);
        __syncthreads();
    }
}

template <bool PASS_C> DI void lru_chunk(const Ctx& F0, int layer, int chunk) {
    Ctx F = F0; OPAQUE_CTX(F);
    const int h = F.wave, lane = F.lane, q = lane >> 4, c = lane & 15, row0 = 64 * chunk; const bool first = chunk_first(chunk);
    LAS unsigned char* T = F.lds + h * 9216; constexpr int TP = 144;
    bf16_t* proj = wsb(F, WS_R);
    {
        const int cc = lane & 7, rg = lane >> 3, ch = 64 * h + 8 * cc; float xr[11][8];
#pragma unroll
        for (int i = 0; i < 11; ++i) { const int tt = 8 * rg - 3 + i;
            if (tt >= 0 || !first) { const u32x4 v = *(const u32x4*)(proj + (size_t)(row0 + tt) * DINP + PC_AX + ch); unpack8(v, xr[i]); }
            else if (chunk >= 256) { const float* sp = F.in[I_SLC] + ((size_t)(layer * 8 + (chunk - 256)) * 3 + (tt + 3)) * 512 + ch; const f32x4 a = *(const f32x4*)sp, b = *(const f32x4*)(sp + 4);
                xr[i][0] = a.x; xr[i][1] = a.y; xr[i][2] = a.z; xr[i][3] = a.w; xr[i][4] = b.x; xr[i][5] = b.y; xr[i][6] = b.z; xr[i][7] = b.w; }
            else {
#pragma unroll
                for (int e = 0; e < 8; ++e) xr[i][e] = 0.f; }
        }
        const float* cwp = F.in[I_LCW] + (size_t)layer * 4 * 512 + ch; const float* cbp = F.in[I_LCB] + layer * 512 + ch;
        float wv[4][8], bv[8];
#pragma unroll
        for (int j = 0; j < 4; ++j) { const f32x4 a = *(const f32x4*)(cwp + j * 512), b = *(const f32x4*)(cwp + j * 512 + 4); wv[j][0] = a.x; wv[j][1] = a.y; wv[j][2] = a.z; wv[j][3] = a.w; wv[j][4] = b.x; wv[j][5] = b.y; wv[j][6] = b.z; wv[j][7] = b.w; }
        { const f32x4 a = *(const f32x4*)cbp, b = *(const f32x4*)(cbp + 4); bv[0] = a.x; bv[1] = a.y; bv[2] = a.z; bv[3] = a.w; bv[4] = b.x; bv[5] = b.y; bv[6] = b.z; bv[7] = b.w; }
#pragma unroll
        for (int r = 0; r < 8; ++r) { float o[8];
#pragma unroll
            for (int e = 0; e < 8; ++e) { float v = bv[e];
#pragma unroll
                for (int j = 0; j < 4; ++j) v += wv[j][e] * xr[r + j][e];
                o[e] = v; }
            *(LAS u32x4*)(T + (8 * rg + r) * TP + cc * 16) = pack8(o); }
    }
    LDS_WAIT();
    bf16x8 af[4][2];
#pragma unroll
    for (int mt = 0; mt < 4; ++mt)
#pragma unroll
        for (int ks = 0; ks < 2; ++ks) af[mt][ks] = frag_row(T, TP, 16 * mt, 32 * ks, lane);
    const bf16_t* wr_t = wsb(F, WS_LRUW) + (size_t)((layer * 2 + 0) * 8 + h) * 4096; const bf16_t* wi_t = wsb(F, WS_LRUW) + (size_t)((layer * 2 + 1) * 8 + h) * 4096;
#pragma unroll 1
    for (int nt = 0; nt < 4; ++nt) {
        bf16x8 br[2], bi[2];
#pragma unroll
        for (int ks = 0; ks < 2; ++ks) { const int o = (16 * nt + c) * 64 + 32 * ks + 8 * q; br[ks] = *(const bf16x8*)(wr_t + o); bi[ks] = *(const bf16x8*)(wi_t + o); }
        f32x4 ar[4], ai[4];
#pragma unroll
        for (int mt = 0; mt < 4; ++mt) { ar[mt] = (f32x4){0.f, 0.f, 0.f, 0.f}; ai[mt] = ar[mt];
#pragma unroll
            for (int ks = 0; ks < 2; ++ks) { ar[mt] = MFMA16(af[mt][ks], br[ks], ar[mt]); ai[mt] = MFMA16(af[mt][ks], bi[ks], ai[mt]); } }
        const int col = 64 * h + 16 * nt + c;
        const float b_r = F.in[I_LBR][layer * 512 + col], b_i = F.in[I_LBI][layer * 512 + col], c8 = -8.f * softplus_f(-F.in[I_LAM][layer * 512 + col]);
        float hc = 0.f, pc = 1.f;
        if (PASS_C) hc = chunk >= 256 ? F.in[I_SLH][(size_t)(layer * 8 + (chunk - 256)) * 512 + col] : wsf(F, WS_LRUS)[(size_t)(2 * NCH + chunk) * 512 + col];
#pragma unroll
        for (int mt = 0; mt < 4; ++mt) {
            float a[4], uu[4];
#pragma unroll
            for (int r = 0; r < 4; ++r) { const int t = 16 * mt + 4 * q + r; const float rg_ = sigm(ar[mt][r] + b_r), ig = sigm(ai[mt][r] + b_i), la = c8 * rg_;
                a[r] = __expf(la); uu[r] = sqrtf(fmaxf(-expm1f(2.f * la), 0.f)) * ig * ld_bf16(T, TP, t, 16 * nt + c); }
            const float P = (a[0] * a[1]) * (a[2] * a[3]); const float Hl = ((uu[0] * a[1] + uu[1]) * a[2] + uu[2]) * a[3] + uu[3];
            float hrun = hc, my_in = 0.f;
#pragma unroll
            for (int qq = 0; qq < 4; ++qq) { const float Pq = __shfl(P, c + 16 * qq), Hq = __shfl(Hl, c + 16 * qq); if (qq == q) my_in = hrun; hrun = Pq * hrun + Hq; pc *= Pq; }
            hc = hrun;
            if (PASS_C) { float hh = my_in;
#pragma unroll
                for (int r = 0; r < 4; ++r) { hh = a[r] * hh + uu[r]; st_bf16(T, TP, 16 * mt + 4 * q + r, 16 * nt + c, hh); } }
        }
        if (!PASS_C) { if (q == 0) { wsf(F, WS_LRUS)[(size_t)chunk * 512 + col] = pc; wsf(F, WS_LRUS)[(size_t)(NCH + chunk) * 512 + col] = hc; } }
        else if (chunk_last(chunk) && q == 0) st_out(F, O_PLH, O_SLH, layer, chunk_seq(chunk), 512)[col] = hc;
    }
    if (PASS_C) {
        LDS_WAIT();
        const int cc = lane & 7, rg = lane >> 3;
#pragma unroll
        for (int i = 0; i < 8; ++i) { const int t = rg + 8 * i; u32x4* gp = (u32x4*)(proj + (size_t)(row0 + t) * DINP + PC_AG + 64 * h + 8 * cc);
            float hv[8], gv[8]; unpack8(*(const LAS u32x4*)(T + t * TP + cc * 16), hv); unpack8(*gp, gv);
#pragma unroll
            for (int e = 0; e < 8; ++e) hv[e] *= gelu_t(gv[e]);
            *gp = pack8(hv); }
        if (chunk_last(chunk)) { float* so = st_out(F, O_PLC, O_SLC, layer, chunk_seq(chunk), 3 * 512);
#pragma unroll
            for (int i = 0; i < 3; ++i) so[i * 512 + 64 * h + lane] = bf2f(proj[(size_t)(row0 + 61 + i) * DINP + PC_AX + 64 * h + lane]); }
    }
    LDS_WAIT();
}

DI void phase_mixer_a(const Ctx& F, int layer) {
    for (int it = blockIdx.x; it < 1034; it += F.G) {
        if (it < 256) la_pass_a<false>(F, layer, it >> 2, it & 3);
        else if (it < 768) la_pass_a<true>(F, layer, (it - 256) >> 3, (it - 256) & 7);
        else if (it < 1024) lru_chunk<false>(F, layer, it - 768);
        else { const int seq = it - 1024, lastrow = seq < 2 ? 8192 * (seq + 1) - 1 : MP + 64 * (seq - 1) - 1;
            float* so = st_out(F, O_PSC, O_SSC, layer, seq, 3 * 1024); const bf16_t* proj = wsb(F, WS_R);
            for (int e = F.tid; e < 3 * 1024; e += 512) so[e] = bf2f(proj[(size_t)(lastrow - 2 + (e >> 10)) * DINP + PC_XBC + (e & 1023)]); }
        __syncthreads();
    }
}
DI void phase_mixer_b(const Ctx& F, int layer) {
    float* ds = wsf(F, WS_DS); const float* dec = wsf(F, WS_DEC);
    for (int e = blockIdx.x * 512 + F.tid; e < 2 * 12 * 8192; e += F.G * 512) {
        const int idx = e & 8191, hh = (e >> 13) % 12, b = e / (12 * 8192);
        const int ln = idx & 63, r = (idx >> 6) & 3, Tt = idx >> 8; const int a = 16 * (Tt >> 3) + 4 * (ln >> 4) + r;
        float v[32];
#pragma unroll
        for (int p = 0; p < 32; ++p) v[p] = ds[((size_t)(32 * b + p) * 12 + hh) * 8192 + idx];
        float S = 0.f;
#pragma unroll
        for (int p = 0; p < 32; ++p) { const int panel = 32 * b + p; const float dc = hh < 4 ? dec[(panel * 4 + hh) * 64 + a] : dec[64 * 4 * 64 + panel * 8 + (hh - 4)];
            ds[((size_t)panel * 12 + hh) * 8192 + idx] = S; S = dc * S + v[p]; }
    }
    {
        const int gw = blockIdx.x * NWAVES + F.wave; float* ls = wsf(F, WS_LRUS);
        if (gw < 1024) { const int b = gw >> 9, ch = gw & 511, l = F.lane; const int c0 = 128 * b + 2 * l;
            const float A0 = ls[(size_t)c0 * 512 + ch], H0 = ls[(size_t)(NCH + c0) * 512 + ch], A1 = ls[(size_t)(c0 + 1) * 512 + ch], H1 = ls[(size_t)(NCH + c0 + 1) * 512 + ch];
            float A = A1 * A0, H = A1 * H0 + H1;
#pragma unroll
            for (int o = 1; o < 64; o <<= 1) { const float Ap = __shfl_up(A, o), Hp = __shfl_up(H, o); if (l >= o) { H = A * Hp + H; A = A * Ap; } }
            float E = __shfl_up(H, 1); if (l == 0) E = 0.f;
            ls[(size_t)(2 * NCH + c0) * 512 + ch] = E; ls[(size_t)(2 * NCH + c0 + 1) * 512 + ch] = A0 * E + H0; }
    }
}
#ifndef MIX_MASK
#define MIX_MASK 7
#endif
DI void phase_mixer_c(const Ctx& F, int layer) {
    for (int it = blockIdx.x; it < 1128; it += F.G) {
        if (it < 512) { if (MIX_MASK & 1) la_pass_c<true>(F, layer, 4 * (it >> 3), 4, it & 7); }
        else if (it < 768) { if (MIX_MASK & 2) la_pass_c<false>(F, layer, 4 * ((it - 512) >> 2), 4, (it - 512) & 3); }
        else if (it < 1032) { if (MIX_MASK & 4) lru_chunk<true>(F, layer, it - 768); }
        else if (it < 1096) { if (MIX_MASK & 1) la_pass_c<true>(F, layer, 256 + ((it - 1032) >> 3), 1, (it - 1032) & 7); }
        else { if (MIX_MASK & 2) la_pass_c<false>(F, layer, 256 + ((it - 1096) >> 2), 1, (it - 1096) & 3); }
        __syncthreads();
    }
}
DI void phase_ssd_norm(const Ctx& F, int layer) {
    const int gw = F.vcu * NWAVES + F.wave, NGW = F.G * NWAVES; bf16_t* proj = wsb(F, WS_R); const float* pss = wsf(F, WS_PSS);
    float gn[8]; { const float* gp = F.in[I_SNORM] + layer * 512 + 8 * F.lane; const f32x4 a = *(const f32x4*)gp, b = *(const f32x4*)(gp + 4); gn[0] = a.x; gn[1] = a.y; gn[2] = a.z; gn[3] = a.w; gn[4] = b.x; gn[5] = b.y; gn[6] = b.z; gn[7] = b.w; }
    for (int m = gw; m < M; m += NGW) {
        const f32x4* p = (const f32x4*)(pss + (size_t)m * 16); const f32x4 a = p[0], b = p[1], c = p[2], d = p[3];
        const float s = ((a.x + a.y) + (a.z + a.w)) + ((b.x + b.y) + (b.z + b.w)) + ((c.x + c.y) + (c.z + c.w)) + ((d.x + d.y) + (d.z + d.w));
        const float rstd = rsqrtf(s * (1.f / 512.f) + EPS);
        u32x4* yp = (u32x4*)(proj + (size_t)m * DINP + PC_CZ + 8 * F.lane); float v[8]; unpack8(*yp, v);
#pragma unroll
        for (int e = 0; e < 8; ++e) v[e] *= rstd * gn[e];
        *yp = pack8(v);
    }
}
DI void phase_final(const Ctx& F) {
    const int gw = F.vcu * NWAVES + F.wave, NGW = F.G * NWAVES; const float* rss = wsf(F, WS_RSSN) + (size_t)XB_PAD * 16; const float* gf = F.in[I_NFIN];
    for (int m = gw; m < M; m += NGW) { const float rs = row_rstd(rss, m); f32x4* x4 = (f32x4*)(F.out + (size_t)m * D) + F.lane;
#pragma unroll
        for (int j = 0; j < 4; ++j) { const f32x4 g = *((const f32x4*)gf + F.lane + 64 * j); x4[64 * j] = x4[64 * j] * rs * g; } }
}

constexpr int PH_PER_LAYER = 9, N_PHASES = 1 + DEPTH * PH_PER_LAYER + 1;
__global__ void __launch_bounds__(NWAVES * 64, 2) mk_fwd(Args args) {
    extern __shared__ __attribute__((aligned(16))) unsigned char lds_raw[];
    Ctx F; F.lds = (LAS unsigned char*)lds_raw; F.in = args.in; F.out = args.out; F.ws = args.ws;
    F.wave = __builtin_amdgcn_readfirstlane((int)threadIdx.x >> 6); F.lane = 0; F.tid = 0;
#define T0() (F.wave == 0 && lane_id() == 0)
    F.G = gridDim.x; { const int bx = blockIdx.x; F.vcu = (F.G % 8 == 0) ? (bx % 8) * (F.G / 8) + bx / 8 : bx; }
    volatile LAS unsigned* MISC = (volatile LAS unsigned*)(F.lds + MISC_OFF);
    if (F.wave == 0) MISC[lane_id()] = 0u;
    __syncthreads();
    XcdBarrier bar; bar.bar = (unsigned*)(args.ws + WS_CTL); bar.x = 0; bar.st = nullptr;
    if (args.use_bar) bar = xcd_barrier_post((unsigned*)(args.ws + WS_CTL), MISC + 8, T0());
    const int lo = args.ph_lo, hi = args.ph_hi;
#ifndef PH_MASK
#define PH_MASK 0xFFFFu
#endif
#define IN(k) (lo <= (k) && (k) < hi)
#define ON(b) ((PH_MASK >> (b)) & 1u)
#define SEAM(k) do { if (IN(k) && IN((k) + 1)) xcd_barrier(bar, T0()); } while (0)
#define GP float* X = C.out; bf16_t* XB = wsb(C, WS_XB) + (size_t)XB_PAD * D; float* RSS = wsf(C, WS_RSS) + (size_t)XB_PAD * 16; bf16_t* XBN = wsb(C, WS_XBN); float* RSSN = wsf(C, WS_RSSN) + (size_t)XB_PAD * 16; \
    (void)X; (void)XB; (void)RSS; (void)XBN; (void)RSSN
#define PHC Ctx C = F; C.lane = lane_id(); C.tid = C.wave * 64 + C.lane; OPAQUE_CTX(C); { size_t zz_ = 0; asm volatile("" : "+s"(zz_)); C.ws = F.ws + zz_; C.out = (float*)((char*)F.out + zz_); }
    if (IN(0) && ON(0)) { PHC; convert_set(C, 0, 1 | 2 | 4 | 8 | 16 | 32 | 64 | 128); p0_rows(C); }
    SEAM(0);
    for (int layer = 0; layer < DEPTH; ++layer) {
        const int pb = 1 + layer * PH_PER_LAYER;
        if (IN(pb + 0) && ON(1)) { PHC; GP;
            pg8::Gemm g{XBN, wsb(C, WS_WIN), D, D, D}; pg8::StaticOrder S; S.init(M / 256, DINP / 256, C.G, (int)blockIdx.x, 0);
            EpiProj E{wsb(C, WS_R), RSSN}; pg8::gemm_phase<EpiProj, pg8::StaticOrder>(C.lds, g, S, E, C.wave);
        }
        SEAM(pb + 0);
        if (IN(pb + 1) && ON(2)) { PHC; phase_mixer_a(C, layer); }
        SEAM(pb + 1);
        if (IN(pb + 2) && ON(3)) { PHC; phase_mixer_b(C, layer);
            if (layer + 1 < DEPTH) convert_set(C, layer + 1, 1);
            if (layer >= 1) convert_set(C, layer, 2 | 4 | 8 | 16 | 32 | 64); }
        SEAM(pb + 2);
        if (IN(pb + 3) && ON(4)) { PHC; phase_mixer_c(C, layer); }
        SEAM(pb + 3);
        if (IN(pb + 4) && ON(5)) { PHC; phase_ssd_norm(C, layer); }
        SEAM(pb + 4);
        if (IN(pb + 5) && ON(6)) { PHC; GP;
            pg8::Gemm g{wsb(C, WS_R) + PC_Y, wsb(C, WS_WOUT), DINP, DMIX, DMIX}; pg8::StaticOrder S; S.init(M / 256, D / 256, C.G, (int)blockIdx.x, 0);
            EpiRes E{layer == 0 ? C.in[I_XP] : X, layer == 0 ? C.in[I_XS] : X + (size_t)MP * D, X, XB, RSS};
            pg8::gemm_phase<EpiRes, pg8::StaticOrder>(C.lds, g, S, E, C.wave);
        }
        SEAM(pb + 5);
        if (IN(pb + 6) && ON(7)) { PHC; GP;
            pg8::Gemm g{XB, wsb(C, WS_WGU), D, D, D}; pg8::StaticOrder S; S.init(67, 2 * DFF / 256, C.G, (int)blockIdx.x, 1);
            EpiFfn E{wsb(C, WS_R), RSS, C.in[I_FCW] + (size_t)layer * 3 * DFF, C.in[I_FCB] + layer * DFF, C.in[I_SFC] + (size_t)layer * 8 * 2 * DFF,
                     C.out + O_PFC + (size_t)layer * 2 * 2 * DFF, C.out + O_SFC + (size_t)layer * 8 * 2 * DFF};
            pg8::gemm_phase<EpiFfn, pg8::StaticOrder>(C.lds, g, S, E, C.wave);
        }
        SEAM(pb + 6);
        if (IN(pb + 7) && ON(8)) { PHC; GP;
            pg8::Gemm g{wsb(C, WS_R), wsb(C, WS_WD), DFF, DFF, DFF}; pg8::StaticOrder S; S.init(M / 256, D / 256, C.G, (int)blockIdx.x, 0);
            EpiRes E{X, X + (size_t)MP * D, X, XB, RSS}; pg8::gemm_phase<EpiRes, pg8::StaticOrder>(C.lds, g, S, E, C.wave);
        }
        SEAM(pb + 7);
        if (IN(pb + 8) && ON(9)) {
            { PHC; pg8::Gemm g{wsb(C, WS_PB), wsb(C, WS_WPP), DPLE, DPLE, DPLE}; pg8::StaticOrder S; S.init(M / 256, D / 256, C.G, (int)blockIdx.x, 0);
              EpiPP E{wsb(C, WS_PPO)}; pg8::gemm_phase<EpiPP, pg8::StaticOrder>(C.lds, g, S, E, C.wave); }
            VM_WAIT(); __syncthreads();
            { PHC; GP; pg8::Gemm g{XB, wsb(C, WS_WPG), D, D, D}; pg8::StaticOrder S; S.init(M / 256, D / 256, C.G, (int)blockIdx.x, 0);
              EpiPle E{X, X, XBN, RSS, RSSN, wsb(C, WS_PPO)}; pg8::gemm_phase<EpiPle, pg8::StaticOrder>(C.lds, g, S, E, C.wave); }
        }
        SEAM(pb + 8);
    }
    if (IN(N_PHASES - 1) && ON(10)) { PHC; phase_final(C); }
#undef IN
#undef ON
#undef SEAM
}

extern "C" void kernel_launch(void* const* d_in, const int* in_sizes, int n_in, void* d_out, int out_size, void* d_ws, size_t ws_size, hipStream_t stream) {
    static int grid = 0;
    if (grid == 0) {
        if (n_in != N_IN || (size_t)out_size != O_END || ws_size < WS_END) { fprintf(stderr, "kernel_launch: unexpected shapes: n_in %d out %d ws %zu (need %d, %zu, %zu)\n", n_in, out_size, ws_size, (int)N_IN, (size_t)O_END, (size_t)WS_END); grid = -1; return; }
        int dev = 0, cus = 0, per_cu = 0;
        if (hipGetDevice(&dev) != hipSuccess || hipDeviceGetAttribute(&cus, hipDeviceAttributeMultiprocessorCount, dev) != hipSuccess) { grid = -1; return; }
        if (hipFuncSetAttribute((const void*)mk_fwd, hipFuncAttributeMaxDynamicSharedMemorySize, LDS_BYTES) != hipSuccess) { fprintf(stderr, "kernel_launch: hipFuncSetAttribute failed\n"); grid = -1; return; }
        if (hipOccupancyMaxActiveBlocksPerMultiprocessor(&per_cu, (const void*)mk_fwd, NWAVES * 64, LDS_BYTES) != hipSuccess || per_cu < 1) { fprintf(stderr, "kernel_launch: occupancy query says %d\n", per_cu); per_cu = 1; }
        (void)hipGetLastError();
        grid = cus;
    }
    if (grid < 0) return;
    (void)hipMemsetAsync((char*)d_ws + WS_CTL, 0, CTL_ZERO_BYTES, stream);
    Args a{};
    for (int i = 0; i < N_IN; ++i) a.in[i] = (const float*)d_in[i];
    a.out = (float*)d_out; a.ws = (unsigned char*)d_ws;
#if MK_PER_PHASE
    for (int p = 0; p < N_PHASES; ++p) { a.ph_lo = p; a.ph_hi = p + 1; a.use_bar = 0; hipLaunchKernelGGL(mk_fwd, dim3(grid), dim3(NWAVES * 64), LDS_BYTES, stream, a); }
#else
    a.ph_lo = 0; a.ph_hi = N_PHASES; a.use_bar = 1;
    void* kargs[] = {&a};
    hipError_t e = hipLaunchCooperativeKernel((const void*)mk_fwd, dim3(grid), dim3(NWAVES * 64), kargs, LDS_BYTES, stream);
    if (e != hipSuccess) fprintf(stderr, "kernel_launch: cooperative launch failed: %s\n", hipGetErrorString(e));
#endif
}
```

Before: 2.734 ms.

## Overlap weight conversion and PLE projection with GEMM phases, use DPP shifts

Moves the next-layer weight conversion (input projection, FFN, PLE weights) out of mixer phase B and onto workgroups 8 and up after the output-projection GEMM. The PLE projection GEMM moves into the down-projection phase so it runs alongside rather than in its own serial step. The FFN conv epilogue replaces two cross-lane __shfl reads with DPP row-rotate ops. It also adds REP_MASK-controlled dry repetition loops for per-phase timing, which are off by default. The aim is to shorten the critical path, at the cost of uneven load across workgroups and more complex ownership of the workspace.

```diff
diff --git a/kernel.hip b/kernel.hip
--- a/kernel.hip
+++ b/kernel.hip
@@ -75,6 +75,7 @@
 DI float gelu_t(float x) { const float u = 1.5957691216f * (x + 0.044715f * x * x * x); return x * __builtin_amdgcn_rcpf(1.f + __expf(-u)); }
 DI float softplus_f(float x) { return fmaxf(x, 0.f) + log1pf(__expf(-fabsf(x))); }
 DI float logsig_f(float x) { return fminf(x, 0.f) - log1pf(__expf(-fabsf(x))); }
+template <int CTRL> DI float dpp_ror(float x) { return __builtin_bit_cast(float, __builtin_amdgcn_update_dpp(0, __builtin_bit_cast(int, x), CTRL, 0xf, 0xf, false)); }
 DI void unpack8(const u32x4 v, float (&o)[8]) {
 #pragma unroll
     for (int i = 0; i < 4; ++i) { o[2 * i] = __uint_as_float(v[i] << 16); o[2 * i + 1] = __uint_as_float(v[i] & 0xffff0000u); }
@@ -314,9 +315,9 @@
         if (n0 + n < N) *(u32x4*)(WT + (size_t)map_row(mode, n0 + n) * K + k0 + 8 * c) = o; }
     LDS_WAIT();
 }
-DI void convert_set(const Ctx& F, int layer, int which) {
+DI void convert_set(const Ctx& F, int layer, int which, int wgi, int nwg) {
     LAS float* scr = (LAS float*)(F.lds + F.wave * 16384);
-    const int gw = F.vcu * NWAVES + F.wave, NGW = F.G * NWAVES;
+    const int gw = wgi * NWAVES + F.wave, NGW = nwg * NWAVES;
     int base = 0;
 #define CONV_MAT(cond, Wp, K_, N_, WTp, mode_, gp) if (cond) { const int ni = ((K_) / 64) * (((N_) + 31) / 32); \
         for (int it = gw - base; it < ni; it += NGW) { if (it >= 0) tr_item(Wp, K_, N_, WTp, mode_, gp, scr, it, F.lane); } base = (base + ni) % NGW; }
@@ -335,12 +336,12 @@
     if (which & 1) {
         u32x4* z = (u32x4*)(wsb(F, WS_WIN) + (size_t)PC_PAD * D); const int n16 = (PC_Y - PC_PAD) * D * 2 / 16;
         u32x4 zv = (u32x4){0u, 0u, 0u, 0u}; asm volatile("" : "+v"(zv));
-        for (int i = blockIdx.x * 512 + F.tid; i < n16; i += F.G * 512) z[i] = zv;
+        for (int i = wgi * 512 + F.tid; i < n16; i += nwg * 512) z[i] = zv;
     }
     if (which & 64) {
         const float* pp = F.in[I_PP] + (size_t)layer * MP * DPLE; const float* ps = F.in[I_PS] + (size_t)layer * MS * DPLE; bf16_t* pb = wsb(F, WS_PB);
         const int n8 = M * DPLE / 8;
-        for (int i = blockIdx.x * 512 + F.tid; i < n8; i += F.G * 512) { const size_t e = (size_t)i * 8; const float* src = e < (size_t)MP * DPLE ? pp + e : ps + (e - (size_t)MP * DPLE);
+        for (int i = wgi * 512 + F.tid; i < n8; i += nwg * 512) { const size_t e = (size_t)i * 8; const float* src = e < (size_t)MP * DPLE ? pp + e : ps + (e - (size_t)MP * DPLE);
             const f32x4 a = *(const f32x4*)src, b = *(const f32x4*)(src + 4); u32x4 o; o.x = pk2(a.x, a.y); o.y = pk2(a.z, a.w); o.z = pk2(b.x, b.y); o.w = pk2(b.z, b.w); *(u32x4*)(pb + e) = o; }
     }
 }
@@ -388,7 +389,7 @@
 };
 struct EpiRes {
     static constexpr bool PERM = false;
-    const float* xin_p; const float* xin_s; float* xout; bf16_t* xb; float* rss;
+    const float* xin_p; const float* xin_s; float* xout; bf16_t* xb; float* rss; bool dry;
     DI void operator()(const f32x4 (&acc)[2][2][4][2], const pg8::Unit& u, int wr, int wc, int fr_, int fq_, LAS unsigned char*) const {
         int fr = fr_, fq = fq_; asm volatile("" : "+v"(fr), "+v"(fq));
         const int row0 = u.arow + wr * 64 + fr, col0 = u.pn * 256 + wc * 32 + 4 * fq;
@@ -402,17 +403,17 @@
                 for (int bj = 0; bj < 2; ++bj)
 #pragma unroll
                     for (int n = 0; n < 2; ++n) { const int co = bj * 128 + n * 16;
-                        const f32x4 xn = *(const f32x4*)(xi + co) + acc[ai][bj][m][n]; *(f32x4*)(xout + off + co) = xn;
-                        u32x2 w; w.x = pg8::cvt_pk_bf16(xn[0], xn[1]); w.y = pg8::cvt_pk_bf16(xn[2], xn[3]); *(u32x2*)(xb + off + co) = w;
+                        const f32x4 xn = *(const f32x4*)(xi + co) + acc[ai][bj][m][n]; if (!dry) *(f32x4*)(xout + off + co) = xn;
+                        u32x2 w; w.x = pg8::cvt_pk_bf16(xn[0], xn[1]); w.y = pg8::cvt_pk_bf16(xn[2], xn[3]); if (!dry) *(u32x2*)(xb + off + co) = w;
                         ss += (xn[0] * xn[0] + xn[1] * xn[1]) + (xn[2] * xn[2] + xn[3] * xn[3]); }
                 ss += __shfl_xor(ss, 16); ss += __shfl_xor(ss, 32);
-                if (fq == 0) rss[(size_t)r * 16 + u.pn * 4 + wc] = ss;
+                if (fq == 0 && !dry) rss[(size_t)r * 16 + u.pn * 4 + wc] = ss;
                 asm volatile("" ::: "memory"); }
     }
 };
 struct EpiPle {
     static constexpr bool PERM = false;
-    const float* xin; float* xout; bf16_t* xb; const float* rss_in; float* rss_out; const bf16_t* pp;
+    const float* xin; float* xout; bf16_t* xb; const float* rss_in; float* rss_out; const bf16_t* pp; bool dry;
     DI void operator()(const f32x4 (&acc)[2][2][4][2], const pg8::Unit& u, int wr, int wc, int fr_, int fq_, LAS unsigned char*) const {
         int fr = fr_, fq = fq_; asm volatile("" : "+v"(fr), "+v"(fq));
         const int row0 = u.arow + wr * 64 + fr, col0 = u.pn * 256 + wc * 32 + 4 * fq;
@@ -428,11 +429,11 @@
                         const u32x2 pw = *(const u32x2*)(pp + off + co);
                         f[0] = sigm(f[0] * rs) * __uint_as_float(pw.x << 16); f[1] = sigm(f[1] * rs) * __uint_as_float(pw.x & 0xffff0000u);
                         f[2] = sigm(f[2] * rs) * __uint_as_float(pw.y << 16); f[3] = sigm(f[3] * rs) * __uint_as_float(pw.y & 0xffff0000u);
-                        const f32x4 xn = *(const f32x4*)(xin + off + co) + f; *(f32x4*)(xout + off + co) = xn;
-                        u32x2 w; w.x = pg8::cvt_pk_bf16(xn[0], xn[1]); w.y = pg8::cvt_pk_bf16(xn[2], xn[3]); *(u32x2*)(xb + off + co) = w;
+                        const f32x4 xn = *(const f32x4*)(xin + off + co) + f; if (!dry) *(f32x4*)(xout + off + co) = xn;
+                        u32x2 w; w.x = pg8::cvt_pk_bf16(xn[0], xn[1]); w.y = pg8::cvt_pk_bf16(xn[2], xn[3]); if (!dry) *(u32x2*)(xb + off + co) = w;
                         ss += (xn[0] * xn[0] + xn[1] * xn[1]) + (xn[2] * xn[2] + xn[3] * xn[3]); }
                 ss += __shfl_xor(ss, 16); ss += __shfl_xor(ss, 32);
-                if (fq == 0) rss_out[(size_t)r * 16 + u.pn * 4 + wc] = ss;
+                if (fq == 0 && !dry) rss_out[(size_t)r * 16 + u.pn * 4 + wc] = ss;
                 asm volatile("" ::: "memory"); }
     }
 };
@@ -476,7 +477,6 @@
                 for (int n = 0; n < 2; ++n) *(LAS f32x4*)(XG + ((2 * ai + wr) * 2 + (fr - 14)) * 128 + wc * 32 + 8 * fq + 4 * n) = acc[ai][0][3][n];
         }
         LDS_WAIT(); __builtin_amdgcn_s_barrier(); asm volatile("" ::: "memory");
-        const int src1 = (lane & 48) | ((fr + 15) & 15), src2 = (lane & 48) | ((fr + 14) & 15);
 #pragma unroll
         for (int n = 0; n < 2; ++n) {
             const int gc = gc0 + 4 * n;
@@ -496,7 +496,7 @@
                     const bool valid = j >= 2 && r < M;
                     const f32x4 cur = acc[ai][0][m][n]; f32x4 r1, r2;
 #pragma unroll
-                    for (int i = 0; i < 4; ++i) { r1[i] = __shfl(cur[i], src1); r2[i] = __shfl(cur[i], src2); }
+                    for (int i = 0; i < 4; ++i) { r1[i] = dpp_ror<0x121>(cur[i]); r2[i] = dpp_ror<0x122>(cur[i]); }
                     f32x4 p1 = fr >= 1 ? r1 : pr1, p2 = fr >= 2 ? r2 : pr2;
                     pr1 = r1; pr2 = r2;
                     if (valid && t < 2) {
@@ -699,7 +699,7 @@
     if (w == 0) { if (SSD) { if (lane == 0) dec[64 * 4 * 64 + panel * 8 + h] = __expf(lastsum); } else dec[(panel * 4 + h) * 64 + lane] = __expf(lastsum); }
 }
 
-template <bool SSD> DI void la_pass_c(const Ctx& F0, int layer, int c0, int nc, int h) {
+template <bool SSD> DI void la_pass_c(const Ctx& F0, int layer, int c0, int nc, int h, bool dry) {
     Ctx F = F0; OPAQUE_CTX(F);
     typedef LAT<SSD> L; LAS unsigned char* lds = F.lds; LAS float* tab = (LAS float*)(lds + L::O_TAB); const int w = F.wave, lane = F.lane, q = lane >> 4, c = lane & 15, mt = w >> 1;
     bf16_t* proj = wsb(F, WS_R);
@@ -736,10 +736,10 @@
             for (int x = 0; x < L::NT_O; ++x) { const int p = 16 * ((w & 1) * L::NT_O + x) + c;
 #pragma unroll
                 for (int r = 0; r < 4; ++r) { const int i = 16 * mt + 4 * q + r; const float y = o1[x][r] + tab[192 + i] * o2[x][r] + Dh * ld_bf16(lds + L::O_VV, L::PV, i, p);
-                    bf16_t* zp = proj + (size_t)(row0 + i) * DINP + PC_CZ + 64 * h + p; const float yg = y * silu_f(bf2f(*zp)); *zp = (bf16_t)f2bf(yg); ss[r] += yg * yg; } }
+                    bf16_t* zp = proj + (size_t)(row0 + i) * DINP + PC_CZ + 64 * h + p; const float yg = y * silu_f(bf2f(*zp)); if (!dry) *zp = (bf16_t)f2bf(yg); ss[r] += yg * yg; } }
 #pragma unroll
             for (int r = 0; r < 4; ++r) { float s = ss[r]; s += __shfl_xor(s, 1); s += __shfl_xor(s, 2); s += __shfl_xor(s, 4); s += __shfl_xor(s, 8);
-                if (c == 0) wsf(F, WS_PSS)[(size_t)(row0 + 16 * mt + 4 * q + r) * 16 + 2 * h + (w & 1)] = s; }
+                if (c == 0 && !dry) wsf(F, WS_PSS)[(size_t)(row0 + 16 * mt + 4 * q + r) * 16 + 2 * h + (w & 1)] = s; }
             __syncthreads();
         } else {
             float ss[4] = {0.f, 0.f, 0.f, 0.f};
@@ -755,9 +755,9 @@
             for (int r = 0; r < 4; ++r) { const int i = 16 * mt + 4 * q + r; const float rstd = rsqrtf((tab[1600 + 2 * i] + tab[1600 + 2 * i + 1]) * (1.f / 128.f) + EPS);
 #pragma unroll
                 for (int x = 0; x < L::NT_O; ++x) { const int e = 16 * ((w & 1) * L::NT_O + x) + c; bf16_t* gp = proj + (size_t)(row0 + i) * DINP + PC_BG + 128 * h + e;
-                    const float y = o1[x][r] * rstd * F.in[I_GNORM][layer * 512 + 128 * h + e] * silu_f(bf2f(*gp)); *gp = (bf16_t)f2bf(y); } }
+                    const float y = o1[x][r] * rstd * F.in[I_GNORM][layer * 512 + 128 * h + e] * silu_f(bf2f(*gp)); if (!dry) *gp = (bf16_t)f2bf(y); } }
         }
-        if (chunk_last(chunk)) { const int seq = chunk_seq(chunk);
+        if (chunk_last(chunk) && !dry) { const int seq = chunk_seq(chunk);
             if (SSD) { float* so = st_out(F, O_PS, O_SS, layer, seq, 8 * 64 * 128) + (size_t)h * 64 * 128;
 #pragma unroll
                 for (int x = 0; x < 4; ++x) { int smt, snt; la_mt_nt<SSD>(4 * w + x, smt, snt); *(f32x4*)(so + (size_t)(16 * snt + c) * 128 + 16 * smt + 4 * q) = S[x]; } }
@@ -766,12 +766,12 @@
                 for (int x = 0; x < 4; ++x) { int smt, snt; la_mt_nt<SSD>(4 * w + x, smt, snt);
 #pragma unroll
                     for (int r = 0; r < 4; ++r) so[(size_t)(16 * smt + 4 * q + r) * 128 + 16 * snt + c] = S[x][r]; } }
-        } else if (cc + 1 < nc) la_write_sb<SSD>(lds, S, w, lane);
+        } else if (cc + 1 < nc && !chunk_last(chunk)) la_write_sb<SSD>(lds, S, w, lane);
         __syncthreads();
     }
 }
 
-template <bool PASS_C> DI void lru_chunk(const Ctx& F0, int layer, int chunk) {
+template <bool PASS_C> DI void lru_chunk(const Ctx& F0, int layer, int chunk, bool dry = false) {
     Ctx F = F0; OPAQUE_CTX(F);
     const int h = F.wave, lane = F.lane, q = lane >> 4, c = lane & 15, row0 = 64 * chunk; const bool first = chunk_first(chunk);
     LAS unsigned char* T = F.lds + h * 9216; constexpr int TP = 144;
@@ -838,7 +838,7 @@
                 for (int r = 0; r < 4; ++r) { hh = a[r] * hh + uu[r]; st_bf16(T, TP, 16 * mt + 4 * q + r, 16 * nt + c, hh); } }
         }
         if (!PASS_C) { if (q == 0) { wsf(F, WS_LRUS)[(size_t)chunk * 512 + col] = pc; wsf(F, WS_LRUS)[(size_t)(NCH + chunk) * 512 + col] = hc; } }
-        else if (chunk_last(chunk) && q == 0) st_out(F, O_PLH, O_SLH, layer, chunk_seq(chunk), 512)[col] = hc;
+        else if (chunk_last(chunk) && q == 0 && !dry) st_out(F, O_PLH, O_SLH, layer, chunk_seq(chunk), 512)[col] = hc;
     }
     if (PASS_C) {
         LDS_WAIT();
@@ -848,8 +848,8 @@
             float hv[8], gv[8]; unpack8(*(const LAS u32x4*)(T + t * TP + cc * 16), hv); unpack8(*gp, gv);
 #pragma unroll
             for (int e = 0; e < 8; ++e) hv[e] *= gelu_t(gv[e]);
-            *gp = pack8(hv); }
-        if (chunk_last(chunk)) { float* so = st_out(F, O_PLC, O_SLC, layer, chunk_seq(chunk), 3 * 512);
+            if (!dry) *gp = pack8(hv); }
+        if (chunk_last(chunk) && !dry) { float* so = st_out(F, O_PLC, O_SLC, layer, chunk_seq(chunk), 3 * 512);
 #pragma unroll
             for (int i = 0; i < 3; ++i) so[i * 512 + 64 * h + lane] = bf2f(proj[(size_t)(row0 + 61 + i) * DINP + PC_AX + 64 * h + lane]); }
     }
@@ -867,7 +867,7 @@
         __syncthreads();
     }
 }
-DI void phase_mixer_b(const Ctx& F, int layer) {
+DI void phase_mixer_b(const Ctx& F, int layer, bool dry) {
     float* ds = wsf(F, WS_DS); const float* dec = wsf(F, WS_DEC);
     for (int e = blockIdx.x * 512 + F.tid; e < 2 * 12 * 8192; e += F.G * 512) {
         const int idx = e & 8191, hh = (e >> 13) % 12, b = e / (12 * 8192);
@@ -878,7 +878,7 @@
         float S = 0.f;
 #pragma unroll
         for (int p = 0; p < 32; ++p) { const int panel = 32 * b + p; const float dc = hh < 4 ? dec[(panel * 4 + hh) * 64 + a] : dec[64 * 4 * 64 + panel * 8 + (hh - 4)];
-            ds[((size_t)panel * 12 + hh) * 8192 + idx] = S; S = dc * S + v[p]; }
+            if (!dry) ds[((size_t)panel * 12 + hh) * 8192 + idx] = S; S = dc * S + v[p]; }
     }
     {
         const int gw = blockIdx.x * NWAVES + F.wave; float* ls = wsf(F, WS_LRUS);
@@ -894,17 +894,17 @@
 #ifndef MIX_MASK
 #define MIX_MASK 7
 #endif
-DI void phase_mixer_c(const Ctx& F, int layer) {
+DI void phase_mixer_c(const Ctx& F, int layer, bool dry) {
     for (int it = blockIdx.x; it < 1128; it += F.G) {
-        if (it < 512) { if (MIX_MASK & 1) la_pass_c<true>(F, layer, 4 * (it >> 3), 4, it & 7); }
-        else if (it < 768) { if (MIX_MASK & 2) la_pass_c<false>(F, layer, 4 * ((it - 512) >> 2), 4, (it - 512) & 3); }
-        else if (it < 1032) { if (MIX_MASK & 4) lru_chunk<true>(F, layer, it - 768); }
-        else if (it < 1096) { if (MIX_MASK & 1) la_pass_c<true>(F, layer, 256 + ((it - 1032) >> 3), 1, (it - 1032) & 7); }
-        else { if (MIX_MASK & 2) la_pass_c<false>(F, layer, 256 + ((it - 1096) >> 2), 1, (it - 1096) & 3); }
+        if (it < 512) { if (MIX_MASK & 1) la_pass_c<true>(F, layer, 4 * (it >> 3), 4, it & 7, dry); }
+        else if (it < 768) { if (MIX_MASK & 2) la_pass_c<false>(F, layer, 4 * ((it - 512) >> 2), 4, (it - 512) & 3, dry); }
+        else if (it < 1032) { if (MIX_MASK & 4) lru_chunk<true>(F, layer, it - 768, dry); }
+        else if (it < 1096) { if (MIX_MASK & 1) la_pass_c<true>(F, layer, 256 + ((it - 1032) >> 3), 1, (it - 1032) & 7, dry); }
+        else { if (MIX_MASK & 2) la_pass_c<false>(F, layer, 256 + ((it - 1096) >> 2), 1, (it - 1096) & 3, dry); }
         __syncthreads();
     }
 }
-DI void phase_ssd_norm(const Ctx& F, int layer) {
+DI void phase_ssd_norm(const Ctx& F, int layer, bool dry) {
     const int gw = F.vcu * NWAVES + F.wave, NGW = F.G * NWAVES; bf16_t* proj = wsb(F, WS_R); const float* pss = wsf(F, WS_PSS);
     float gn[8]; { const float* gp = F.in[I_SNORM] + layer * 512 + 8 * F.lane; const f32x4 a = *(const f32x4*)gp, b = *(const f32x4*)(gp + 4); gn[0] = a.x; gn[1] = a.y; gn[2] = a.z; gn[3] = a.w; gn[4] = b.x; gn[5] = b.y; gn[6] = b.z; gn[7] = b.w; }
     for (int m = gw; m < M; m += NGW) {
@@ -943,53 +943,66 @@
 #define IN(k) (lo <= (k) && (k) < hi)
 #define ON(b) ((PH_MASK >> (b)) & 1u)
 #define SEAM(k) do { if (IN(k) && IN((k) + 1)) xcd_barrier(bar, T0()); } while (0)
+#ifndef REP_MASK
+#define REP_MASK 0
+#endif
+#define REPS(b) ((REP_MASK >> (b)) & 1)
+#define XBAR() do { if (args.use_bar) xcd_barrier(bar, T0()); } while (0)
 #define GP float* X = C.out; bf16_t* XB = wsb(C, WS_XB) + (size_t)XB_PAD * D; float* RSS = wsf(C, WS_RSS) + (size_t)XB_PAD * 16; bf16_t* XBN = wsb(C, WS_XBN); float* RSSN = wsf(C, WS_RSSN) + (size_t)XB_PAD * 16; \
     (void)X; (void)XB; (void)RSS; (void)XBN; (void)RSSN
 #define PHC Ctx C = F; C.lane = lane_id(); C.tid = C.wave * 64 + C.lane; OPAQUE_CTX(C); { size_t zz_ = 0; asm volatile("" : "+s"(zz_)); C.ws = F.ws + zz_; C.out = (float*)((char*)F.out + zz_); }
-    if (IN(0) && ON(0)) { PHC; convert_set(C, 0, 1 | 2 | 4 | 8 | 16 | 32 | 64 | 128); p0_rows(C); }
+    for (int rr_ = 0; rr_ <= REPS(0); ++rr_) { if (IN(0) && ON(0)) { PHC; convert_set(C, 0, 1 | 2 | 4 | 8 | 16 | 32 | 64 | 128, C.vcu, C.G); p0_rows(C); } if (rr_ < REPS(0)) XBAR(); }
     SEAM(0);
     for (int layer = 0; layer < DEPTH; ++layer) {
         const int pb = 1 + layer * PH_PER_LAYER;
+        for (int rr_ = 0; rr_ <= REPS(1); ++rr_) { if (rr_) XBAR();
         if (IN(pb + 0) && ON(1)) { PHC; GP;
             pg8::Gemm g{XBN, wsb(C, WS_WIN), D, D, D}; pg8::StaticOrder S; S.init(M / 256, DINP / 256, C.G, (int)blockIdx.x, 0);
             EpiProj E{wsb(C, WS_R), RSSN}; pg8::gemm_phase<EpiProj, pg8::StaticOrder>(C.lds, g, S, E, C.wave);
-        }
+        } }
         SEAM(pb + 0);
-        if (IN(pb + 1) && ON(2)) { PHC; phase_mixer_a(C, layer); }
+        for (int rr_ = 0; rr_ <= REPS(2); ++rr_) { if (rr_) XBAR(); if (IN(pb + 1) && ON(2)) { PHC; phase_mixer_a(C, layer); } }
         SEAM(pb + 1);
-        if (IN(pb + 2) && ON(3)) { PHC; phase_mixer_b(C, layer);
-            if (layer + 1 < DEPTH) convert_set(C, layer + 1, 1);
-            if (layer >= 1) convert_set(C, layer, 2 | 4 | 8 | 16 | 32 | 64); }
+        for (int rr_ = 0; rr_ <= REPS(3); ++rr_) { if (rr_) XBAR();
+        if (IN(pb + 2) && ON(3)) { PHC; phase_mixer_b(C, layer, rr_ < REPS(3));
+            if (layer >= 1) convert_set(C, layer, 2, C.vcu, C.G); } }
         SEAM(pb + 2);
-        if (IN(pb + 3) && ON(4)) { PHC; phase_mixer_c(C, layer); }
+        for (int rr_ = 0; rr_ <= REPS(4); ++rr_) { if (rr_) XBAR(); if (IN(pb + 3) && ON(4)) { PHC; phase_mixer_c(C, layer, rr_ < REPS(4)); } }
         SEAM(pb + 3);
-        if (IN(pb + 4) && ON(5)) { PHC; phase_ssd_norm(C, layer); }
+        for (int rr_ = 0; rr_ <= REPS(5); ++rr_) { if (rr_) XBAR(); if (IN(pb + 4) && ON(5)) { PHC; phase_ssd_norm(C, layer, rr_ < REPS(5)); } }
         SEAM(pb + 4);
+        for (int rr_ = 0; rr_ <= REPS(6); ++rr_) { if (rr_) XBAR(); const bool dry_ = rr_ < REPS(6);
         if (IN(pb + 5) && ON(6)) { PHC; GP;
             pg8::Gemm g{wsb(C, WS_R) + PC_Y, wsb(C, WS_WOUT), DINP, DMIX, DMIX}; pg8::StaticOrder S; S.init(M / 256, D / 256, C.G, (int)blockIdx.x, 0);
-            EpiRes E{layer == 0 ? C.in[I_XP] : X, layer == 0 ? C.in[I_XS] : X + (size_t)MP * D, X, XB, RSS};
+            EpiRes E{layer == 0 ? C.in[I_XP] : X, layer == 0 ? C.in[I_XS] : X + (size_t)MP * D, X, XB, RSS, dry_};
             pg8::gemm_phase<EpiRes, pg8::StaticOrder>(C.lds, g, S, E, C.wave);
-        }
+            if (!dry_ && C.G > 8 && (int)blockIdx.x >= 8) { __syncthreads();
+                if (layer + 1 < DEPTH) convert_set(C, layer + 1, 1, (int)blockIdx.x - 8, C.G - 8);
+                if (layer >= 1) convert_set(C, layer, 4 | 8 | 16 | 32 | 64, (int)blockIdx.x - 8, C.G - 8); }
+        } }
         SEAM(pb + 5);
+        for (int rr_ = 0; rr_ <= REPS(7); ++rr_) { if (rr_) XBAR();
         if (IN(pb + 6) && ON(7)) { PHC; GP;
             pg8::Gemm g{XB, wsb(C, WS_WGU), D, D, D}; pg8::StaticOrder S; S.init(67, 2 * DFF / 256, C.G, (int)blockIdx.x, 1);
             EpiFfn E{wsb(C, WS_R), RSS, C.in[I_FCW] + (size_t)layer * 3 * DFF, C.in[I_FCB] + layer * DFF, C.in[I_SFC] + (size_t)layer * 8 * 2 * DFF,
                      C.out + O_PFC + (size_t)layer * 2 * 2 * DFF, C.out + O_SFC + (size_t)layer * 8 * 2 * DFF};
             pg8::gemm_phase<EpiFfn, pg8::StaticOrder>(C.lds, g, S, E, C.wave);
-        }
+        } }
         SEAM(pb + 6);
+        for (int rr_ = 0; rr_ <= REPS(8); ++rr_) { if (rr_) XBAR(); const bool dry_ = rr_ < REPS(8);
         if (IN(pb + 7) && ON(8)) { PHC; GP;
             pg8::Gemm g{wsb(C, WS_R), wsb(C, WS_WD), DFF, DFF, DFF}; pg8::StaticOrder S; S.init(M / 256, D / 256, C.G, (int)blockIdx.x, 0);
-            EpiRes E{X, X + (size_t)MP * D, X, XB, RSS}; pg8::gemm_phase<EpiRes, pg8::StaticOrder>(C.lds, g, S, E, C.wave);
-        }
+            EpiRes E{X, X + (size_t)MP * D, X, XB, RSS, dry_}; pg8::gemm_phase<EpiRes, pg8::StaticOrder>(C.lds, g, S, E, C.wave);
+            if (!dry_ && (C.G <= 8 || (int)blockIdx.x >= 8)) { const int sh = C.G > 8 ? 8 : 0;
+                pg8::Gemm g2{wsb(C, WS_PB), wsb(C, WS_WPP), DPLE, DPLE, DPLE}; pg8::StaticOrder S2; S2.init(M / 256, D / 256, C.G - sh, (int)blockIdx.x - sh, 0);
+                EpiPP E2{wsb(C, WS_PPO)}; pg8::gemm_phase<EpiPP, pg8::StaticOrder>(C.lds, g2, S2, E2, C.wave); }
+        } }
         SEAM(pb + 7);
+        for (int rr_ = 0; rr_ <= REPS(9); ++rr_) { if (rr_) XBAR(); const bool dry_ = rr_ < REPS(9);
         if (IN(pb + 8) && ON(9)) {
-            { PHC; pg8::Gemm g{wsb(C, WS_PB), wsb(C, WS_WPP), DPLE, DPLE, DPLE}; pg8::StaticOrder S; S.init(M / 256, D / 256, C.G, (int)blockIdx.x, 0);
-              EpiPP E{wsb(C, WS_PPO)}; pg8::gemm_phase<EpiPP, pg8::StaticOrder>(C.lds, g, S, E, C.wave); }
-            VM_WAIT(); __syncthreads();
             { PHC; GP; pg8::Gemm g{XB, wsb(C, WS_WPG), D, D, D}; pg8::StaticOrder S; S.init(M / 256, D / 256, C.G, (int)blockIdx.x, 0);
-              EpiPle E{X, X, XBN, RSS, RSSN, wsb(C, WS_PPO)}; pg8::gemm_phase<EpiPle, pg8::StaticOrder>(C.lds, g, S, E, C.wave); }
-        }
+              EpiPle E{X, X, XBN, RSS, RSSN, wsb(C, WS_PPO), dry_}; pg8::gemm_phase<EpiPle, pg8::StaticOrder>(C.lds, g, S, E, C.wave); }
+        } }
         SEAM(pb + 8);
     }
     if (IN(N_PHASES - 1) && ON(10)) { PHC; phase_final(C); }
```

New measurement: 2.658 ms. -2.8%, faster.
